# Kernel optimization log

Hardware: AMD Instinct MI355X
Metric: run time of the kernel (lower is better)

Reference implementation:

```python
"""One inference step of a 1-layer hybrid streaming encoder (chunk-causal, CHUNK=64).

Layer: x -> RMSNorm -> ONE combined input projection whose columns are partitioned into
  [MLA q-latent (Q_LORA) | MLA kv-latent (KV_LORA) | MLA decoupled rotary key (ROPE_DIM) | Conformer-conv GLU input (2*CONV_CH)]
  head group A: multi-head latent attention (8 heads, compressed KV latent + shared rotary key),
                block-causal chunk mask
  head group B: Conformer convolution module (GLU -> causal depthwise conv width 31 -> LayerNorm over
                channels -> swish); its final pointwise projection is the shared output projection
  per-group output RMSNorm, concat [MLA 512 | conv 512] -> ONE output projection -> residual add
  -> RMSNorm -> SwiGLU FFN -> residual add; final RMSNorm.

Inputs:
  x_prompt        (BATCH, SEQ, D_MODEL)            first chunks, positions 0..SEQ-1
  x_sample        (DEC_BATCH, DEC_SEQ, D_MODEL)    next frames, positions PAST_LEN..PAST_LEN+DEC_SEQ-1
  cache_kv_latent (DEPTH, DEC_BATCH, PAST_LEN, KV_LORA)  normalised compressed KV latent rows
  cache_k_rope    (DEPTH, DEC_BATCH, PAST_LEN, ROPE_DIM) rotated decoupled rotary key rows
  state_conv      (DEPTH, DEC_BATCH, CONV_W-1, CONV_CH)  last 30 GLU-output rows (depthwise conv input)
  then the weights.
Returns the tuple
  (y_prompt      (BATCH, SEQ, D_MODEL),
   y_sample      (DEC_BATCH, DEC_SEQ, D_MODEL),
   new_kv_prompt (DEPTH, BATCH, SEQ, KV_LORA),
   new_kr_prompt (DEPTH, BATCH, SEQ, ROPE_DIM),
   new_cv_prompt (DEPTH, BATCH, CONV_W-1, CONV_CH),
   new_kv_sample (DEPTH, DEC_BATCH, DEC_SEQ, KV_LORA),
   new_kr_sample (DEPTH, DEC_BATCH, DEC_SEQ, ROPE_DIM),
   new_cv_sample (DEPTH, DEC_BATCH, CONV_W-1, CONV_CH))
"""
import math
import jax, jax.numpy as jnp
from jax import lax

D_MODEL = 1024
BATCH = 8
SEQ = 2048
DEPTH = 1
DEC_BATCH = 16
DEC_SEQ = 16
PAST_LEN = 4096

CHUNK = 64
Q_BLOCK = 128
MIX_WIDTH = D_MODEL
MLA_HEADS = 8
NOPE_DIM = 64
ROPE_DIM = 32
V_DIM = 64
MLA_WIDTH = MLA_HEADS * V_DIM
Q_LORA = 384
KV_LORA = 256
ROPE_THETA = 10000.0
ATTN_SCALE = 1.0 / math.sqrt(NOPE_DIM + ROPE_DIM)
CONV_CH = MIX_WIDTH - MLA_WIDTH
CONV_W = 31
CONV_STATE = CONV_W - 1
D_FF = -(-8 * D_MODEL // (3 * 256)) * 256
IN_WIDTH = Q_LORA + KV_LORA + ROPE_DIM + 2 * CONV_CH
EPS = 1e-6


def rms_norm(x, g):
    xf = x.astype(jnp.float32)
    y = xf * lax.rsqrt(jnp.mean(xf * xf, axis=-1, keepdims=True) + EPS)
    return y.astype(x.dtype) * g


def layer_norm(x, g, b):
    xf = x.astype(jnp.float32)
    mu = jnp.mean(xf, axis=-1, keepdims=True)
    xc = xf - mu
    y = xc * lax.rsqrt(jnp.mean(xc * xc, axis=-1, keepdims=True) + EPS)
    return y.astype(x.dtype) * g + b


def rope_angles(pos):
    inv = 1.0 / (ROPE_THETA ** (jnp.arange(0, ROPE_DIM, 2, dtype=jnp.float32) / ROPE_DIM))
    ang = pos.astype(jnp.float32)[:, None] * inv[None, :]
    return jnp.cos(ang), jnp.sin(ang)


def apply_rope(x, cos, sin):
    xf = x.astype(jnp.float32)
    x1, x2 = xf[..., : ROPE_DIM // 2], xf[..., ROPE_DIM // 2:]
    return jnp.concatenate([x1 * cos - x2 * sin, x2 * cos + x1 * sin], axis=-1).astype(x.dtype)


def latent_attend(q_lat, q_pe, c_kv, k_pe, mask):
    s = (jnp.einsum('bqhc,bkc->bhqk', q_lat, c_kv)
         + jnp.einsum('bqhr,bkr->bhqk', q_pe, k_pe)).astype(jnp.float32) * ATTN_SCALE
    if mask is not None:
        s = jnp.where(mask, s, -1e30)
    p = jax.nn.softmax(s, axis=-1).astype(c_kv.dtype)
    return jnp.einsum('bhqk,bkc->bqhc', p, c_kv)


def token_mixers(hn, pos, ckv_past, kpe_past, conv_past,
                 w_in, g_q, w_uq, g_kv, w_uk, w_uv, w_dw, b_dw, g_cn, b_cn, g_om, g_oc, w_out):
    B, S, _ = hn.shape
    proj = hn @ w_in
    cq, ckv, kpe, conv_in = jnp.split(
        proj, [Q_LORA, Q_LORA + KV_LORA, Q_LORA + KV_LORA + ROPE_DIM], axis=-1)
    cos, sin = rope_angles(pos)
    q = (rms_norm(cq, g_q) @ w_uq).reshape(B, S, MLA_HEADS, NOPE_DIM + ROPE_DIM)
    q_nope, q_pe = q[..., :NOPE_DIM], q[..., NOPE_DIM:]
    q_pe = apply_rope(q_pe, cos[:, None, :], sin[:, None, :])
    q_lat = jnp.einsum('bshd,chd->bshc', q_nope, w_uk)
    ckv = rms_norm(ckv, g_kv)
    kpe = apply_rope(kpe, cos, sin)
    a, gate = jnp.split(conv_in, 2, axis=-1)
    u = a * jax.nn.sigmoid(gate)
    if ckv_past is None:
        nb = S // Q_BLOCK
        k_chunk = jnp.arange(S) // CHUNK

        def block(args):
            qi, ql, qp = args
            q_chunk = (qi * Q_BLOCK + jnp.arange(Q_BLOCK)) // CHUNK
            mask = k_chunk[None, :] <= q_chunk[:, None]
            return latent_attend(ql, qp, ckv, kpe, mask)

        qlb = q_lat.reshape(B, nb, Q_BLOCK, MLA_HEADS, KV_LORA).swapaxes(0, 1)
        qpb = q_pe.reshape(B, nb, Q_BLOCK, MLA_HEADS, ROPE_DIM).swapaxes(0, 1)
        o_lat = lax.map(block, (jnp.arange(nb), qlb, qpb))
        o_lat = o_lat.swapaxes(0, 1).reshape(B, S, MLA_HEADS, KV_LORA)
        conv_full = jnp.pad(u, ((0, 0), (CONV_STATE, 0), (0, 0)))
    else:
        keys_c = jnp.concatenate([ckv_past, ckv], axis=1)
        keys_r = jnp.concatenate([kpe_past, kpe], axis=1)
        o_lat = latent_attend(q_lat, q_pe, keys_c, keys_r, None)
        conv_full = jnp.concatenate([conv_past, u], axis=1)
    o_mla = jnp.einsum('bshc,chd->bshd', o_lat, w_uv).reshape(B, S, MLA_WIDTH)
    dw = lax.conv_general_dilated(conv_full, w_dw[:, None, :], (1,), 'VALID',
                                  dimension_numbers=('NWC', 'WIO', 'NWC'),
                                  feature_group_count=CONV_CH) + b_dw
    conv_out = jax.nn.silu(layer_norm(dw, g_cn, b_cn))
    mixed = jnp.concatenate([rms_norm(o_mla, g_om), rms_norm(conv_out, g_oc)], axis=-1) @ w_out
    new_conv = conv_full[:, -CONV_STATE:]
    return mixed, ckv, kpe, new_conv


def encoder_layer(x, pos, ckv_past, kpe_past, conv_past, ln_mix, ln_ffn, w_gate, w_up, w_down, mix_params):
    mixed, ckv, kpe, new_conv = token_mixers(rms_norm(x, ln_mix), pos, ckv_past, kpe_past, conv_past, *mix_params)
    h = x + mixed
    f = rms_norm(h, ln_ffn)
    h = h + (jax.nn.silu(f @ w_gate) * (f @ w_up)) @ w_down
    return h, ckv, kpe, new_conv


def setup_inputs(seed: int = 0) -> dict:
    key = jax.random.key(seed)
    ks = jax.random.split(key, 32)
    n = lambda k, shape, s: jax.random.normal(k, shape, jnp.float32) * s
    gain = lambda k, shape: 1.0 + 0.05 * jax.random.normal(k, shape, jnp.float32)
    return {
        "x_prompt": n(ks[0], (BATCH, SEQ, D_MODEL), 1.0),
        "x_sample": n(ks[1], (DEC_BATCH, DEC_SEQ, D_MODEL), 1.0),
        "cache_kv_latent": n(ks[2], (DEPTH, DEC_BATCH, PAST_LEN, KV_LORA), 1.0),
        "cache_k_rope": n(ks[3], (DEPTH, DEC_BATCH, PAST_LEN, ROPE_DIM), 1.0),
        "state_conv": n(ks[4], (DEPTH, DEC_BATCH, CONV_STATE, CONV_CH), 0.5),
        "ln_mix": gain(ks[5], (DEPTH, D_MODEL)),
        "w_in": n(ks[6], (DEPTH, D_MODEL, IN_WIDTH), D_MODEL ** -0.5),
        "g_q": gain(ks[7], (DEPTH, Q_LORA)),
        "w_uq": n(ks[8], (DEPTH, Q_LORA, MLA_HEADS * (NOPE_DIM + ROPE_DIM)), Q_LORA ** -0.5),
        "g_kv": gain(ks[9], (DEPTH, KV_LORA)),
        "w_uk": n(ks[10], (DEPTH, KV_LORA, MLA_HEADS, NOPE_DIM), KV_LORA ** -0.5),
        "w_uv": n(ks[11], (DEPTH, KV_LORA, MLA_HEADS, V_DIM), KV_LORA ** -0.5),
        "w_dw": n(ks[12], (DEPTH, CONV_W, CONV_CH), CONV_W ** -0.5),
        "b_dw": n(ks[13], (DEPTH, CONV_CH), 0.02),
        "g_cn": gain(ks[14], (DEPTH, CONV_CH)),
        "b_cn": n(ks[15], (DEPTH, CONV_CH), 0.02),
        "g_om": gain(ks[16], (DEPTH, MLA_WIDTH)),
        "g_oc": gain(ks[17], (DEPTH, CONV_CH)),
        "w_out": n(ks[18], (DEPTH, MIX_WIDTH, D_MODEL), MIX_WIDTH ** -0.5),
        "ln_ffn": gain(ks[19], (DEPTH, D_MODEL)),
        "w_gate": n(ks[20], (DEPTH, D_MODEL, D_FF), D_MODEL ** -0.5),
        "w_up": n(ks[21], (DEPTH, D_MODEL, D_FF), D_MODEL ** -0.5),
        "w_down": n(ks[22], (DEPTH, D_FF, D_MODEL), D_FF ** -0.5),
        "g_final": gain(ks[23], (D_MODEL,)),
    }


def reference(x_prompt, x_sample, cache_kv_latent, cache_k_rope, state_conv,
              ln_mix, w_in, g_q, w_uq, g_kv, w_uk, w_uv, w_dw, b_dw, g_cn, b_cn, g_om, g_oc,
              w_out, ln_ffn, w_gate, w_up, w_down, g_final):
    past_len = cache_kv_latent.shape[2]
    pos_p = jnp.arange(x_prompt.shape[1])
    pos_s = past_len + jnp.arange(x_sample.shape[1])
    hp, hs = x_prompt, x_sample
    kv_p, kr_p, cv_p, kv_s, kr_s, cv_s = [], [], [], [], [], []
    for l in range(DEPTH):
        mix_params = (w_in[l], g_q[l], w_uq[l], g_kv[l], w_uk[l], w_uv[l], w_dw[l], b_dw[l],
                      g_cn[l], b_cn[l], g_om[l], g_oc[l], w_out[l])
        hp, a, b, c = encoder_layer(hp, pos_p, None, None, None, ln_mix[l], ln_ffn[l],
                                    w_gate[l], w_up[l], w_down[l], mix_params)
        kv_p.append(a); kr_p.append(b); cv_p.append(c)
        hs, a, b, c = encoder_layer(hs, pos_s, cache_kv_latent[l], cache_k_rope[l], state_conv[l],
                                    ln_mix[l], ln_ffn[l], w_gate[l], w_up[l], w_down[l], mix_params)
        kv_s.append(a); kr_s.append(b); cv_s.append(c)
    y_prompt = rms_norm(hp, g_final)
    y_sample = rms_norm(hs, g_final)
    return (y_prompt, y_sample,
            jnp.stack(kv_p), jnp.stack(kr_p), jnp.stack(cv_p),
            jnp.stack(kv_s), jnp.stack(kr_s), jnp.stack(cv_s))
```

## Files before the change

### kernel.hip

```cpp
#include <hip/hip_runtime.h>
#include <hip/hip_bf16.h>
#include <cstdio>
#include <cstdint>
#include <cmath>
#define LAS __attribute__((address_space(3)))
#define GAS __attribute__((address_space(1)))

constexpr int DM = 1024, NBATCH = 8, SEQ = 2048, SBATCH = 16, SSEQ = 16, PAST = 4096;
constexpr int TP = NBATCH * SEQ, TS = SBATCH * SSEQ, T = TP + TS;
constexpr int QL = 384, KVL = 256, RD = 32, CC = 512, INW = 1696, NH = 8, DFF = 2816, CW = 31, CST = 30;
constexpr int N1 = 1792, NQ = 768, NKV = 1024, NGU = 2 * DFF;
constexpr float EPS = 1e-6f;
constexpr float QSCALE = 0.10206207261596575f * 1.4426950408889634f;
constexpr int NPOS = SEQ + SSEQ;
constexpr size_t O_Y = 0, O_KVP = (size_t)T * DM, O_KRP = O_KVP + (size_t)TP * KVL, O_CVP = O_KRP + (size_t)TP * RD,
                 O_KVS = O_CVP + (size_t)NBATCH * CST * CC, O_KRS = O_KVS + (size_t)TS * KVL, O_CVS = O_KRS + (size_t)TS * RD, O_END = O_CVS + (size_t)SBATCH * CST * CC;
__device__ __forceinline__ int posidx(int row) { return row < TP ? (row & (SEQ - 1)) : SEQ + ((row - TP) & (SSEQ - 1)); }

namespace pg8 {
#define PG8_LAS __attribute__((address_space(3)))
typedef unsigned short bf16_t;
typedef short bf16x8 __attribute__((ext_vector_type(8)));
typedef float f32x4 __attribute__((ext_vector_type(4)));
typedef unsigned u32x4 __attribute__((ext_vector_type(4)));
constexpr int BM = 256, BK = 64, HALF = 128, HTB = HALF * BK * 2  , STAGE_BYTES = 8 * HTB, NXCD = 8, WGM = 8;

__host__ __device__ __forceinline__ int lds_byte(int r, int c) { const int st = (r >> 4) * 2 + (c >> 5), rr = r & 15, cc = c & 31, ob = rr * 64 + cc * 2; return st * 1024 + (ob ^ (((ob >> 9) & 1) << 5)); }
__host__ __device__ __forceinline__ void stage_rc(int b, int& R, int& C) { const int st = b / 1024, sb = b % 1024, swz = sb ^ (((sb >> 9) & 1) << 5); R = (st >> 1) * 16 + swz / 64; C = (st & 1) * 32 + (swz % 64) / 2; }
__host__ __device__ __forceinline__ int perm32(int rho) { const int n = rho >> 4, i = rho & 15; return 8 * (i >> 2) + 4 * n + (i & 3); }

struct Unit { int pm, pn, kt0, nt, kind; };
struct Gemm { const bf16_t* A; const bf16_t* Bt; int M, N, K; };

struct StaticOrder {
    int nM, nN, nwg, G, c;
    __host__ __device__ void init(int M, int N, int G_, int c_) { nM = M / BM; nN = N / BM; nwg = nM * nN; G = G_; c = c_; }
    __host__ __device__ bool next(int i, Unit& u) const {
        const long L = (long)i * G + c; if (L >= nwg) return false;
        int wgid = (int)L; { const int q = nwg / NXCD, r = nwg % NXCD, xcd = wgid % NXCD, off = wgid / NXCD; wgid = (xcd < r ? xcd * (q + 1) : r * (q + 1) + (xcd - r) * q) + off; }
        const int nig = WGM * nN, gid = wgid / nig, fm = gid * WGM, gsz = (nM - fm) < WGM ? (nM - fm) : WGM;
        u.pm = fm + ((wgid % nig) % gsz); u.pn = (wgid % nig) / gsz; u.kt0 = 0; u.nt = 0; u.kind = 0; return true;
    }
    __device__ __forceinline__ void a_ready(const Unit&) const {}
    __device__ __forceinline__ void done(const Unit&) const {}
};


__device__ __forceinline__ unsigned cvt_pk_bf16(float lo, float hi) { unsigned r; asm volatile("v_cvt_pk_bf16_f32 %0, %1, %2" : "=v"(r) : "v"(lo), "v"(hi)); return r; }
__device__ __forceinline__ u32x4 pack8(f32x4 a, f32x4 b) { u32x4 w; w.x = cvt_pk_bf16(a[0], a[1]); w.y = cvt_pk_bf16(a[2], a[3]); w.z = cvt_pk_bf16(b[0], b[1]); w.w = cvt_pk_bf16(b[2], b[3]); return w; }
__device__ __forceinline__ float sq4(f32x4 v) { return (v[0] * v[0] + v[1] * v[1]) + (v[2] * v[2] + v[3] * v[3]); }
__device__ __forceinline__ float sigm(float x) { return __builtin_amdgcn_rcpf(1.f + __builtin_amdgcn_exp2f(-1.4426950408889634f * x)); }
__device__ __forceinline__ f32x4 sigm4(f32x4 x) { return (f32x4){sigm(x[0]), sigm(x[1]), sigm(x[2]), sigm(x[3])}; }
__device__ __forceinline__ void rope4(const float* tab, f32x4& x1, f32x4& x2) {
    const f32x4 t0 = *(const f32x4*)tab, t1 = *(const f32x4*)(tab + 4);
    const f32x4 c = {t0[0], t0[2], t1[0], t1[2]}, s = {t0[1], t0[3], t1[1], t1[3]};
    const f32x4 y1 = x1 * c - x2 * s, y2 = x2 * c + x1 * s; x1 = y1; x2 = y2;
}

struct EpiBf16 {
    static constexpr bool PERM = true, AFTER_DRAIN = false, HAS_INIT = false;
    bf16_t* O; int ldc; int split_cols; size_t split_stride;
    __device__ __forceinline__ void operator()(const f32x4 (&acc)[2][2][4][2], const Unit& u, int wr, int wc, int fr, int fq) const {
        const int row0 = u.pm * BM + wr * 64 + fr; int colt = u.pn * BM; bf16_t* base = O;
        if (split_cols) { const int t = colt / split_cols; base += (size_t)t * split_stride; colt -= t * split_cols; }
        const int col0 = colt + wc * 32 + 8 * fq;
#pragma unroll
        for (int ai = 0; ai < 2; ++ai)
#pragma unroll
            for (int m = 0; m < 4; ++m) { bf16_t* rowp = base + (size_t)(row0 + ai * HALF + m * 16) * ldc + col0;
#pragma unroll
                for (int bj = 0; bj < 2; ++bj) *(u32x4*)(rowp + bj * HALF) = pack8(acc[ai][bj][m][0], acc[ai][bj][m][1]); }
    }
};

struct EpiProj {
    static constexpr bool PERM = true, AFTER_DRAIN = false, HAS_INIT = false;
    bf16_t *CKVN, *CQ, *KPE, *U; float* out; float* ssq_q; const float* g_kv; const float* rope; PG8_LAS float* ex;
    __device__ __forceinline__ void operator()(const f32x4 (&acc)[2][2][4][2], const Unit& u, int wr, int wc, int fr, int fq) const {
        const bool smp = (u.pm == TP / BM);
        const int rl0 = wr * 64 + fr;
        if (u.pn == 0) {
#pragma unroll
            for (int ai = 0; ai < 2; ++ai)
#pragma unroll
                for (int m = 0; m < 4; ++m) { float s = 0.f;
#pragma unroll
                    for (int bj = 0; bj < 2; ++bj) s += sq4(acc[ai][bj][m][0]) + sq4(acc[ai][bj][m][1]);
                    s += __shfl_xor(s, 16); s += __shfl_xor(s, 32);
                    if (fq == 0) ex[(ai * HALF + rl0 + m * 16) * 4 + wc] = s; }
            asm volatile("s_waitcnt lgkmcnt(0)" ::: "memory"); __builtin_amdgcn_s_barrier(); asm volatile("" ::: "memory");
            const int c0 = wc * 32 + 8 * fq;
            f32x4 g[2][2];
#pragma unroll
            for (int bj = 0; bj < 2; ++bj)
#pragma unroll
                for (int n = 0; n < 2; ++n) g[bj][n] = *(const f32x4*)(g_kv + c0 + bj * HALF + 4 * n);
            float* okv = smp ? out + O_KVS : out + O_KVP + (size_t)u.pm * BM * KVL;
#pragma unroll
            for (int ai = 0; ai < 2; ++ai)
#pragma unroll
                for (int m = 0; m < 4; ++m) { const int rl = ai * HALF + rl0 + m * 16; const f32x4 e = *(const PG8_LAS f32x4*)(ex + rl * 4);
                    const float r = rsqrtf(((e[0] + e[1]) + (e[2] + e[3])) * (1.0f / KVL) + EPS);
                    float* of = okv + (size_t)rl * KVL + c0; bf16_t* ob = CKVN + ((size_t)u.pm * BM + rl) * KVL + c0;
#pragma unroll
                    for (int bj = 0; bj < 2; ++bj) { const f32x4 v0 = acc[ai][bj][m][0] * r * g[bj][0], v1 = acc[ai][bj][m][1] * r * g[bj][1];
                        *(f32x4*)(of + bj * HALF) = v0; *(f32x4*)(of + bj * HALF + 4) = v1; *(u32x4*)(ob + bj * HALF) = pack8(v0, v1); } }
        } else if (u.pn <= 2) {
            const int nbj = (u.pn == 1) ? 2 : 1;
            const int cq0 = (u.pn - 1) * BM + wc * 32 + 8 * fq;
#pragma unroll
            for (int ai = 0; ai < 2; ++ai)
#pragma unroll
                for (int m = 0; m < 4; ++m) { const size_t row = (size_t)u.pm * BM + ai * HALF + rl0 + m * 16; float s = 0.f;
#pragma unroll
                    for (int bj = 0; bj < 2; ++bj) if (bj < nbj) { const f32x4 v0 = acc[ai][bj][m][0], v1 = acc[ai][bj][m][1]; s += sq4(v0) + sq4(v1);
                        *(u32x4*)(CQ + row * QL + cq0 + bj * HALF) = pack8(v0, v1); }
                    s += __shfl_xor(s, 16); s += __shfl_xor(s, 32);
                    if (fq == 0) atomicAdd(ssq_q + row, s);
                    if (u.pn == 2 && wc == 0) { f32x4 x1 = acc[ai][1][m][0], x2 = acc[ai][1][m][1];
                        rope4(rope + ((size_t)posidx((int)row) * 16 + 4 * fq) * 2, x1, x2);
                        float* okr = smp ? out + O_KRS + (row - TP) * RD : out + O_KRP + row * RD;
                        *(f32x4*)(okr + 4 * fq) = x1; *(f32x4*)(okr + 16 + 4 * fq) = x2; *(u32x4*)(KPE + row * RD + 8 * fq) = pack8(x1, x2); } }
        } else {
            const int cu = (u.pn - 3) * HALF + wc * 32 + 8 * fq;
            const bool cvp = !smp && ((u.pm & 7) == 7);
#pragma unroll
            for (int ai = 0; ai < 2; ++ai)
#pragma unroll
                for (int m = 0; m < 4; ++m) { const int rl = ai * HALF + rl0 + m * 16; const size_t row = (size_t)u.pm * BM + rl;
                    const f32x4 u0 = acc[ai][0][m][0] * sigm4(acc[ai][1][m][0]), u1 = acc[ai][0][m][1] * sigm4(acc[ai][1][m][1]);
                    *(u32x4*)(U + row * CC + cu) = pack8(u0, u1);
                    if (smp) { const int r = rl, b = r >> 4, s = r & 15; float* o = out + O_CVS + ((size_t)b * CST + (CST - SSEQ) + s) * CC + cu; *(f32x4*)o = u0; *(f32x4*)(o + 4) = u1; }
                    else if (cvp && rl >= BM - CST) { float* o = out + O_CVP + ((size_t)(u.pm >> 3) * CST + (rl - (BM - CST))) * CC + cu; *(f32x4*)o = u0; *(f32x4*)(o + 4) = u1; } }
        }
    }
};

struct EpiQ {
    static constexpr bool PERM = true, AFTER_DRAIN = false, HAS_INIT = false;
    bf16_t* Q; const float* ssq_q; const float* rope;
    __device__ __forceinline__ void operator()(const f32x4 (&acc)[2][2][4][2], const Unit& u, int wr, int wc, int fr, int fq) const {
        float rr[2][4];
#pragma unroll
        for (int ai = 0; ai < 2; ++ai)
#pragma unroll
            for (int m = 0; m < 4; ++m) rr[ai][m] = ssq_q[(size_t)u.pm * BM + ai * HALF + wr * 64 + m * 16 + fr];
#pragma unroll
        for (int ai = 0; ai < 2; ++ai)
#pragma unroll
            for (int m = 0; m < 4; ++m) { const size_t row = (size_t)u.pm * BM + ai * HALF + wr * 64 + m * 16 + fr;
                const float rq = rsqrtf(rr[ai][m] * (1.0f / QL) + EPS) * QSCALE; const float* tab = rope + (size_t)posidx((int)row) * 32;
#pragma unroll
                for (int bj = 0; bj < 2; ++bj) { const int c0 = u.pn * BM + bj * HALF + wc * 32 + 8 * fq; const int gi = (c0 >> 3) % 12;
                    f32x4 v0 = acc[ai][bj][m][0] * rq, v1 = acc[ai][bj][m][1] * rq;
                    const int g = gi >= 8 ? gi - 8 : 0; f32x4 y1 = v0, y2 = v1; rope4(tab + g * 8, y1, y2);
                    if (gi >= 8) { v0 = y1; v1 = y2; }
                    *(u32x4*)(Q + row * NQ + c0) = pack8(v0, v1); }
                asm volatile("" ::: "memory"); }
    }
};

struct PanelSplitOrder {
    StaticOrder so; int nmini, mt;
    __device__ __forceinline__ void init(int G_, int c_, int K, int mt_, bool minis = true) { so.init(TP, DM, G_, c_); mt = mt_; nmini = minis ? 4 * (K / BK / mt_) : 0; }
    __device__ __forceinline__ bool next(int i, Unit& u) const {
        const long L = (long)i * so.G + so.c;
        if (L < so.nwg) return so.next(i, u);
        const int m = (int)(L - so.nwg); if (m >= nmini) return false;
        u.pm = TP / BM; u.pn = m & 3; u.kt0 = (m >> 2) * mt; u.nt = mt; u.kind = 1; return true;
    }
    __device__ __forceinline__ void a_ready(const Unit&) const {}
    __device__ __forceinline__ void done(const Unit&) const {}
};

struct EpiWo {
    static constexpr bool PERM = true, AFTER_DRAIN = false, HAS_INIT = true;
    const float* xp; bf16_t* HB; float* ssq_h; float* SLAB; int mt; int probe;
    __device__ __forceinline__ void init(f32x4 (&acc)[2][2][4][2], const Unit& u, int wr, int wc, int fr, int fq) const {
        const int cb = u.pn * BM + wc * 32 + 8 * fq;
        if (u.kind == 0) {
#pragma unroll
            for (int ai = 0; ai < 2; ++ai)
#pragma unroll
                for (int m = 0; m < 4; ++m) { const float* xr = xp + ((size_t)u.pm * BM + ai * HALF + wr * 64 + m * 16 + fr) * DM + cb;
#pragma unroll
                    for (int bj = 0; bj < 2; ++bj)
#pragma unroll
                        for (int n = 0; n < 2; ++n) acc[ai][bj][m][n] = *(const f32x4*)(xr + bj * HALF + 4 * n); }
        } else {
#pragma unroll
            for (int ai = 0; ai < 2; ++ai)
#pragma unroll
                for (int m = 0; m < 4; ++m)
#pragma unroll
                    for (int bj = 0; bj < 2; ++bj)
#pragma unroll
                        for (int n = 0; n < 2; ++n) acc[ai][bj][m][n] = (f32x4){0.f, 0.f, 0.f, 0.f};
        }
    }
    __device__ __forceinline__ void operator()(const f32x4 (&acc)[2][2][4][2], const Unit& u, int wr, int wc, int fr, int fq) const {
        const int cb = u.pn * BM + wc * 32 + 8 * fq;
        if (probe == 2) {
#pragma unroll
            for (int ai = 0; ai < 2; ++ai)
#pragma unroll
                for (int bj = 0; bj < 2; ++bj)
#pragma unroll
                    for (int m = 0; m < 4; ++m) asm volatile("" :: "v"(acc[ai][bj][m][0]), "v"(acc[ai][bj][m][1]));
            return; }
        if (u.kind == 0) {
#pragma unroll
            for (int ai = 0; ai < 2; ++ai)
#pragma unroll
                for (int m = 0; m < 4; ++m) { const size_t row = (size_t)u.pm * BM + ai * HALF + wr * 64 + m * 16 + fr; float s = 0.f;
#pragma unroll
                    for (int bj = 0; bj < 2; ++bj) { *(u32x4*)(HB + row * DM + cb + bj * HALF) = pack8(acc[ai][bj][m][0], acc[ai][bj][m][1]); s += sq4(acc[ai][bj][m][0]) + sq4(acc[ai][bj][m][1]); }
                    s += __shfl_xor(s, 16); s += __shfl_xor(s, 32);
                    if (fq == 0) atomicAdd(ssq_h + row, s); }
        } else { const int sl = u.kt0 / mt;
#pragma unroll
            for (int ai = 0; ai < 2; ++ai)
#pragma unroll
                for (int m = 0; m < 4; ++m) { const int rl = ai * HALF + wr * 64 + m * 16 + fr;
#pragma unroll
                    for (int bj = 0; bj < 2; ++bj) { float* sp = SLAB + ((size_t)sl * BM + rl) * DM + cb + bj * HALF; *(f32x4*)sp = acc[ai][bj][m][0]; *(f32x4*)(sp + 4) = acc[ai][bj][m][1]; } }
        }
    }
};

struct EpiGU {
    static constexpr bool PERM = true, AFTER_DRAIN = false, HAS_INIT = false;
    bf16_t* ACT; const float* ssq_h; int probe;
    __device__ __forceinline__ void operator()(const f32x4 (&acc)[2][2][4][2], const Unit& u, int wr, int wc, int fr, int fq) const {
        if (probe == 2) {
#pragma unroll
            for (int ai = 0; ai < 2; ++ai)
#pragma unroll
                for (int bj = 0; bj < 2; ++bj)
#pragma unroll
                    for (int m = 0; m < 4; ++m) asm volatile("" :: "v"(acc[ai][bj][m][0]), "v"(acc[ai][bj][m][1]));
            return; }
        const int c0 = u.pn * HALF + wc * 32 + 8 * fq;
        float rr[2][4];
#pragma unroll
        for (int ai = 0; ai < 2; ++ai)
#pragma unroll
            for (int m = 0; m < 4; ++m) rr[ai][m] = ssq_h[(size_t)u.pm * BM + ai * HALF + wr * 64 + m * 16 + fr];
#pragma unroll
        for (int ai = 0; ai < 2; ++ai)
#pragma unroll
            for (int m = 0; m < 4; ++m) { const size_t row = (size_t)u.pm * BM + ai * HALF + wr * 64 + m * 16 + fr;
                const float r = rsqrtf(rr[ai][m] * (1.0f / DM) + EPS);
                const f32x4 g0 = acc[ai][0][m][0] * r, g1 = acc[ai][0][m][1] * r, u0 = acc[ai][1][m][0] * r, u1 = acc[ai][1][m][1] * r;
                const u32x4 w = pack8(g0 * sigm4(g0) * u0, g1 * sigm4(g1) * u1);
                if (probe != 3) *(u32x4*)(ACT + row * DFF + c0) = w; else asm volatile("" :: "v"(w)); }
    }
};

struct EpiDown {
    static constexpr bool PERM = true, AFTER_DRAIN = false, HAS_INIT = true;
    bf16_t* H2; const bf16_t* HB; float* SLAB; int mt;
    __device__ __forceinline__ void init(f32x4 (&acc)[2][2][4][2], const Unit& u, int wr, int wc, int fr, int fq) const {
        const int cb = u.pn * BM + wc * 32 + 8 * fq;
        if (u.kind == 0) {
#pragma unroll
            for (int ai = 0; ai < 2; ++ai)
#pragma unroll
                for (int m = 0; m < 4; ++m) { const bf16_t* p = HB + ((size_t)u.pm * BM + ai * HALF + wr * 64 + m * 16 + fr) * DM + cb;
#pragma unroll
                    for (int bj = 0; bj < 2; ++bj) { const u32x4 h = *(const u32x4*)(p + bj * HALF);
                        acc[ai][bj][m][0] = (f32x4){__uint_as_float(h.x << 16), __uint_as_float(h.x & 0xffff0000u), __uint_as_float(h.y << 16), __uint_as_float(h.y & 0xffff0000u)};
                        acc[ai][bj][m][1] = (f32x4){__uint_as_float(h.z << 16), __uint_as_float(h.z & 0xffff0000u), __uint_as_float(h.w << 16), __uint_as_float(h.w & 0xffff0000u)}; } }
        } else {
#pragma unroll
            for (int ai = 0; ai < 2; ++ai)
#pragma unroll
                for (int m = 0; m < 4; ++m)
#pragma unroll
                    for (int bj = 0; bj < 2; ++bj)
#pragma unroll
                        for (int n = 0; n < 2; ++n) acc[ai][bj][m][n] = (f32x4){0.f, 0.f, 0.f, 0.f};
        }
    }
    __device__ __forceinline__ void operator()(const f32x4 (&acc)[2][2][4][2], const Unit& u, int wr, int wc, int fr, int fq) const {
        const int sl = u.kt0 / mt; const int cb = u.pn * BM + wc * 32 + 8 * fq;
        if (u.kind == 0) {
#pragma unroll
            for (int ai = 0; ai < 2; ++ai)
#pragma unroll
                for (int m = 0; m < 4; ++m) { bf16_t* p = H2 + ((size_t)u.pm * BM + ai * HALF + wr * 64 + m * 16 + fr) * DM + cb;
#pragma unroll
                    for (int bj = 0; bj < 2; ++bj) *(u32x4*)(p + bj * HALF) = pack8(acc[ai][bj][m][0], acc[ai][bj][m][1]); }
        } else {
#pragma unroll
            for (int ai = 0; ai < 2; ++ai)
#pragma unroll
                for (int m = 0; m < 4; ++m) { const int rl = ai * HALF + wr * 64 + m * 16 + fr;
#pragma unroll
                    for (int bj = 0; bj < 2; ++bj) { float* p = SLAB + ((size_t)sl * BM + rl) * DM + cb + bj * HALF; *(f32x4*)p = acc[ai][bj][m][0]; *(f32x4*)(p + 4) = acc[ai][bj][m][1]; } }
        }
    }
};

template <class Epi, class Sched, bool ALIGN_EPI = false, bool SP2 = false>
__device__ __forceinline__ void gemm_phase(PG8_LAS unsigned char* lds, const Gemm g, const Sched& S, const Epi& E) {
    int tid_ = threadIdx.x; asm volatile("" : "+v"(tid_));
    const int tid = tid_, wid = __builtin_amdgcn_readfirstlane(tid >> 6), lane = tid & 63, wr = wid >> 2, wc = wid & 3, fr = lane & 15, fq = lane >> 4;
    int K_ = g.K; asm volatile("" : "+s"(K_));
    const int K = K_, nt = K / BK;
    unsigned voffA[2], voffB[2];
#pragma unroll
    for (int i = 0; i < 2; ++i) { int R, C; stage_rc(tid * 16 + i * 8192, R, C); const int Rb = Epi::PERM ? ((R & ~31) + perm32(R & 31)) : R;
        voffA[i] = (unsigned)(R * K + C) * 2u; voffB[i] = (unsigned)(Rb * K + C) * 2u; }
    const size_t kstep = (size_t)(BK * 2);
    const size_t hstep = (size_t)HALF * K * 2;
    const size_t tstep = 2 * hstep;
    const unsigned ldsw = (unsigned)wid * 1024u;
    const int aoff = lds_byte(wr * 64 + fr, fq * 8), boff = lds_byte(wc * 32 + fr, fq * 8);
#define PG8_SA(b, h) (((b) * 2 + (h)) * HTB)
#define PG8_SB(b, h) ((4 + (b) * 2 + (h)) * HTB)
#define PG8_STAGE(bufoff, gbase, voff) do { _Pragma("unroll") for (int _i = 0; _i < 2; ++_i) \
        __builtin_amdgcn_global_load_lds((const unsigned*)((const char*)(gbase) + (voff)[_i]), (PG8_LAS unsigned*)(lds + (bufoff) + ldsw + _i * 8192), 16, 0, 0); } while (0)
#define PG8_LDA(dst, b, h) do { _Pragma("unroll") for (int m = 0; m < 4; ++m) _Pragma("unroll") for (int k = 0; k < 2; ++k) dst[m][k] = *(const PG8_LAS bf16x8*)(lds + PG8_SA(b, h) + aoff + m * 2048 + k * 1024); } while (0)
#define PG8_LDB(dst, b, h) do { _Pragma("unroll") for (int n = 0; n < 2; ++n) _Pragma("unroll") for (int k = 0; k < 2; ++k) dst[n][k] = *(const PG8_LAS bf16x8*)(lds + PG8_SB(b, h) + boff + n * 2048 + k * 1024); } while (0)
#define PG8_MMA(ai, bj, At, Bt) do { __builtin_amdgcn_s_setprio(1); _Pragma("unroll") for (int m = 0; m < 4; ++m) _Pragma("unroll") for (int n = 0; n < 2; ++n) _Pragma("unroll") for (int k = 0; k < 2; ++k) \
        acc[ai][bj][m][n] = __builtin_amdgcn_mfma_f32_16x16x32_bf16(Bt[n][k], At[m][k], acc[ai][bj][m][n], 0, 0, 0); __builtin_amdgcn_s_setprio(0); } while (0)
#define PG8_WAIT_V(n) asm volatile("s_waitcnt vmcnt(" #n ")" ::: "memory")
#define PG8_WAIT_L(n) asm volatile("s_waitcnt lgkmcnt(" #n ")" ::: "memory")
#define PG8_BAR __builtin_amdgcn_s_barrier()
#define PG8_SCHED __builtin_amdgcn_sched_barrier(0)
    Unit cur, nxt; int ui = 0;
    if (!S.next(0, cur)) return;
    f32x4 acc[2][2][4][2];
#define PG8_ACC_INIT(u) do { if constexpr (Epi::HAS_INIT) { int t3 = tid; asm volatile("" : "+v"(t3)); E.init(acc, (u), wr, wc, t3 & 15, (t3 >> 4) & 3); } else { \
        _Pragma("unroll") for (int a = 0; a < 2; ++a) _Pragma("unroll") for (int b = 0; b < 2; ++b) _Pragma("unroll") for (int m = 0; m < 4; ++m) _Pragma("unroll") for (int n = 0; n < 2; ++n) acc[a][b][m][n] = (f32x4){0.f, 0.f, 0.f, 0.f}; } } while (0)
    PG8_ACC_INIT(cur);
    bf16x8 At[4][2], B0[2][2], B1[2][2];
#define PG8_UA(u) ((const char*)g.A + (size_t)(u).pm * tstep + (size_t)(u).kt0 * kstep)
#define PG8_UB(u) ((const char*)g.Bt + (size_t)(u).pn * tstep + (size_t)(u).kt0 * kstep)
    const char* cA = PG8_UA(cur); const char* cB = PG8_UB(cur);
    S.a_ready(cur);
    if constexpr (SP2) {
        PG8_STAGE(PG8_SB(0, 0), cB, voffB); PG8_STAGE(PG8_SB(0, 1), cB + hstep, voffB); PG8_STAGE(PG8_SA(0, 0), cA, voffA); PG8_STAGE(PG8_SA(0, 1), cA + hstep, voffA);
        if (wr == 1) PG8_BAR;
        PG8_WAIT_V(2); PG8_BAR;
        PG8_STAGE(PG8_SB(1, 0), cB + kstep, voffB); PG8_STAGE(PG8_SA(1, 0), cA + kstep, voffA); PG8_STAGE(PG8_SB(1, 1), cB + hstep + kstep, voffB);
        PG8_WAIT_V(6); PG8_BAR;
    } else {
        PG8_STAGE(PG8_SB(0, 0), cB, voffB); PG8_STAGE(PG8_SA(0, 0), cA, voffA); PG8_STAGE(PG8_SB(0, 1), cB + hstep, voffB); PG8_STAGE(PG8_SA(0, 1), cA + hstep, voffA);
        if (wr == 1) PG8_BAR;
        PG8_WAIT_V(4); PG8_BAR;
        PG8_STAGE(PG8_SB(1, 0), cB + kstep, voffB); PG8_STAGE(PG8_SA(1, 0), cA + kstep, voffA); PG8_STAGE(PG8_SB(1, 1), cB + hstep + kstep, voffB);
        PG8_WAIT_V(6); PG8_BAR;
    }
    for (;;) {
        const bool has_next = S.next(ui + 1, nxt);
        const char* nA = has_next ? PG8_UA(nxt) : cA; const char* nB = has_next ? PG8_UB(nxt) : cB;
        const int unt = cur.nt ? cur.nt : nt;
        for (int t = 0; t < unt; t += 2) {
            const bool last = (t == unt - 2);
            const char* a1 = cA + (size_t)(t + 1) * kstep;
            const char* a2 = last ? nA : cA + (size_t)(t + 2) * kstep; const char* b2 = last ? nB : cB + (size_t)(t + 2) * kstep;
            const char* a3 = a2 + kstep; const char* b3 = b2 + kstep;
            if (last && has_next) S.a_ready(nxt);
            if constexpr (SP2) {
            PG8_LDB(B0, 0, 0); PG8_LDB(B1, 0, 1); PG8_SCHED; PG8_LDA(At, 0, 0); PG8_STAGE(PG8_SA(1, 1), a1 + hstep, voffA);
            PG8_WAIT_V(8); PG8_WAIT_L(0); PG8_BAR; PG8_MMA(0, 0, At, B0); PG8_MMA(0, 1, At, B1); PG8_BAR; PG8_SCHED;
            PG8_LDA(At, 0, 1); PG8_STAGE(PG8_SB(0, 0), b2, voffB); PG8_STAGE(PG8_SB(0, 1), b2 + hstep, voffB); PG8_STAGE(PG8_SA(0, 0), a2, voffA);
            PG8_WAIT_V(8); PG8_WAIT_L(0); PG8_BAR; PG8_MMA(1, 0, At, B0); PG8_MMA(1, 1, At, B1); PG8_BAR; PG8_SCHED;
            PG8_LDB(B0, 1, 0); PG8_LDB(B1, 1, 1); PG8_SCHED; PG8_LDA(At, 1, 0); PG8_STAGE(PG8_SA(0, 1), a2 + hstep, voffA);
            PG8_WAIT_V(8); PG8_WAIT_L(0); PG8_BAR; PG8_MMA(0, 0, At, B0); PG8_MMA(0, 1, At, B1); PG8_BAR; PG8_SCHED;
            PG8_LDA(At, 1, 1); PG8_STAGE(PG8_SB(1, 0), b3, voffB); PG8_STAGE(PG8_SB(1, 1), b3 + hstep, voffB); PG8_STAGE(PG8_SA(1, 0), a3, voffA);
            PG8_WAIT_V(8); PG8_WAIT_L(0); PG8_BAR; PG8_MMA(1, 0, At, B0); PG8_MMA(1, 1, At, B1); PG8_BAR; PG8_SCHED;
            } else {
            PG8_LDB(B0, 0, 0); PG8_SCHED; PG8_LDA(At, 0, 0); PG8_STAGE(PG8_SA(1, 1), a1 + hstep, voffA);
            PG8_WAIT_L(8); PG8_BAR; PG8_WAIT_L(0); PG8_MMA(0, 0, At, B0); PG8_BAR; PG8_SCHED;
            PG8_LDB(B1, 0, 1); PG8_STAGE(PG8_SB(0, 0), b2, voffB);
            PG8_BAR; PG8_WAIT_L(0); PG8_MMA(0, 1, At, B1); PG8_BAR;
            PG8_LDA(At, 0, 1); PG8_STAGE(PG8_SA(0, 0), a2, voffA);
            PG8_BAR; PG8_WAIT_L(0); PG8_MMA(1, 0, At, B0); PG8_BAR; PG8_SCHED;
            PG8_STAGE(PG8_SB(0, 1), b2 + hstep, voffB);
            PG8_WAIT_V(6); PG8_BAR; PG8_MMA(1, 1, At, B1); PG8_BAR;
            PG8_LDB(B0, 1, 0); PG8_SCHED; PG8_LDA(At, 1, 0); PG8_STAGE(PG8_SA(0, 1), a2 + hstep, voffA);
            PG8_WAIT_L(8); PG8_BAR; PG8_WAIT_L(0); PG8_MMA(0, 0, At, B0); PG8_BAR; PG8_SCHED;
            PG8_LDB(B1, 1, 1); PG8_STAGE(PG8_SB(1, 0), b3, voffB);
            PG8_BAR; PG8_WAIT_L(0); PG8_MMA(0, 1, At, B1); PG8_BAR;
            PG8_LDA(At, 1, 1); PG8_STAGE(PG8_SA(1, 0), a3, voffA);
            PG8_BAR; PG8_WAIT_L(0); PG8_MMA(1, 0, At, B0); PG8_BAR; PG8_SCHED;
            PG8_STAGE(PG8_SB(1, 1), b3 + hstep, voffB);
            PG8_WAIT_V(6); PG8_BAR; PG8_MMA(1, 1, At, B1); PG8_BAR;
            }
        }
        if constexpr (ALIGN_EPI) { if (wr == 0) PG8_BAR; }
        if constexpr (!Epi::AFTER_DRAIN) { int t2 = tid; asm volatile("" : "+v"(t2)); const int fr2 = t2 & 15, fq2 = (t2 >> 4) & 3;
            E(acc, cur, wr, wc, fr2, fq2); S.done(cur); }
        if (!has_next) break;
        PG8_ACC_INIT(nxt);
        cur = nxt; cA = nA; cB = nB; ++ui;
        if constexpr (ALIGN_EPI) { if (wr == 1) PG8_BAR; }
    }
    PG8_WAIT_V(0);
    if constexpr (!ALIGN_EPI) { if (wr == 0) PG8_BAR; }
    PG8_BAR;
    if constexpr (Epi::AFTER_DRAIN) { E.fused(acc, cur, wr, wc, fr, fq, lds, wid, lane); S.done(cur); }
#undef PG8_ACC_INIT
#undef PG8_UA
#undef PG8_UB
#undef PG8_SA
#undef PG8_SB
#undef PG8_STAGE
#undef PG8_LDA
#undef PG8_LDB
#undef PG8_MMA
#undef PG8_WAIT_V
#undef PG8_WAIT_L
#undef PG8_BAR
#undef PG8_SCHED
}
}
namespace att {
using bf16x8 = __attribute__((ext_vector_type(8))) short;
using s16x4 = __attribute__((ext_vector_type(4))) short;
using f32x16 = __attribute__((ext_vector_type(16))) float;
using f32x4 = __attribute__((ext_vector_type(4))) float;
using u32x4 = __attribute__((ext_vector_type(4))) unsigned;
using u32x2 = __attribute__((ext_vector_type(2))) unsigned;
typedef unsigned short bf16;
typedef LAS char* lptr;
typedef short v4i16_t __attribute__((ext_vector_type(4)));
#define SBAR() __builtin_amdgcn_sched_barrier(0)
__device__ __forceinline__ int crow(int r, int hi) { return (r & 3) + 8 * (r >> 2) + 4 * hi; }
__device__ __forceinline__ void glds16(const void* gsrc, unsigned lds_dst) { unsigned keep;
    asm volatile("s_mov_b32 %0, m0\n\ts_mov_b32 m0, %2\n\ts_nop 0\n\tglobal_load_lds_dwordx4 %1, off\n\ts_mov_b32 m0, %0" : "=&s"(keep) : "v"(gsrc), "s"(lds_dst) : "memory"); }
__device__ __forceinline__ float max3f(float a, float b, float c) { float r; asm("v_max3_f32 %0, %1, %2, %3" : "=v"(r) : "v"(a), "v"(b), "v"(c)); return r; }
__device__ __forceinline__ float max2f(float a, float b) { float r; asm("v_max_f32_e32 %0, %1, %2" : "=v"(r) : "v"(a), "v"(b)); return r; }
typedef float f32x2_t __attribute__((ext_vector_type(2))); typedef __bf16 bf16x2_t __attribute__((ext_vector_type(2)));
__device__ __forceinline__ unsigned cvtpk_s(float lo, float hi) { f32x2_t v = {lo, hi}; bf16x2_t b = __builtin_convertvector(v, bf16x2_t); return __builtin_bit_cast(unsigned, b); }
__device__ __forceinline__ unsigned short f2bf(float f) { unsigned u = __builtin_bit_cast(unsigned, f); return (unsigned short)((u + 0x7fffu + ((u >> 16) & 1u)) >> 16); }
__device__ __forceinline__ float wave_sum(float v) {
    v += __builtin_bit_cast(float, __builtin_amdgcn_update_dpp(0, __builtin_bit_cast(int, v), 0xB1, 0xF, 0xF, true));
    v += __builtin_bit_cast(float, __builtin_amdgcn_update_dpp(0, __builtin_bit_cast(int, v), 0x4E, 0xF, 0xF, true));
    v += __builtin_bit_cast(float, __builtin_amdgcn_update_dpp(0, __builtin_bit_cast(int, v), 0x141, 0xF, 0xF, true));
    v += __builtin_bit_cast(float, __builtin_amdgcn_update_dpp(0, __builtin_bit_cast(int, v), 0x140, 0xF, 0xF, true));
    { auto r = __builtin_amdgcn_permlane16_swap(__float_as_uint(v), __float_as_uint(v), false, false); v = __uint_as_float(r[0]) + __uint_as_float(r[1]); }
    { auto r = __builtin_amdgcn_permlane32_swap(__float_as_uint(v), __float_as_uint(v), false, false); v = __uint_as_float(r[0]) + __uint_as_float(r[1]); }
    return v;
}
#define WAIT_ALL_BAR() asm volatile("s_waitcnt vmcnt(0) lgkmcnt(0)\n\ts_barrier" ::: "memory")

constexpr int KSLOT = 12288, VSLOT = 8192, NKS = 2, NVS = 3;
constexpr int L_K = 0, L_V = NKS * KSLOT, L_WS = L_V + NVS * VSLOT, L_OST = L_WS + 8 * 256, L_END = L_OST + 8 * 4096;

__device__ __forceinline__ void qkt6(f32x16& p0, f32x16& p1, const char* Kslot, const bf16x8* qr, int r32, int hi) {
    const char* kb = Kslot + hi * 1024 + r32 * 16;
    const f32x16 z = f32x16{};
#pragma unroll
    for (int d0 = 0; d0 < 6; ++d0) {
        const bf16x8 b0 = *reinterpret_cast<const bf16x8*>(kb + d0 * 2048);
        const bf16x8 b1 = *reinterpret_cast<const bf16x8*>(kb + d0 * 2048 + 512);
        if (d0 == 0) { p0 = __builtin_amdgcn_mfma_f32_32x32x16_bf16(b0, qr[0], z, 0, 0, 0); p1 = __builtin_amdgcn_mfma_f32_32x32x16_bf16(b1, qr[0], z, 0, 0, 0); }
        else { p0 = __builtin_amdgcn_mfma_f32_32x32x16_bf16(b0, qr[d0], p0, 0, 0, 0); p1 = __builtin_amdgcn_mfma_f32_32x32x16_bf16(b1, qr[d0], p1, 0, 0, 0); } }
}
__device__ __forceinline__ float rowmax(const f32x16& p0, const f32x16& p1) {
    float a = max3f(p0[0], p0[1], p1[0]), b = max3f(p0[2], p0[3], p1[1]); a = max3f(a, p1[2], p1[3]);
#pragma unroll
    for (int r = 4; r < 16; r += 4) { a = max3f(a, p0[r], p0[r + 1]); b = max3f(b, p0[r + 2], p0[r + 3]); a = max3f(a, p1[r], p1[r + 1]); b = max3f(b, p1[r + 2], p1[r + 3]); }
    const float m = max2f(a, b);
    auto rr = __builtin_amdgcn_permlane32_swap(__float_as_uint(m), __float_as_uint(m), false, false);
    return max2f(__uint_as_float(rr[0]), __uint_as_float(rr[1]));
}
__device__ __forceinline__ void pv(f32x16* o, int vb, bf16x8 pa0, bf16x8 pa1, bf16x8 pa2, bf16x8 pa3) {
#pragma unroll
    for (int d0 = 0; d0 < 2; ++d0) { s16x4 lo[4], hi[4];
#pragma unroll
        for (int ks = 0; ks < 4; ++ks) {
            asm volatile("ds_read_b64_tr_b16 %0,%1 offset:%c2" : "=&v"(lo[ks]) : "v"(vb), "i"(d0 * 4096 + ks * 1024) : "memory");
            asm volatile("ds_read_b64_tr_b16 %0,%1 offset:%c2" : "=&v"(hi[ks]) : "v"(vb), "i"(d0 * 4096 + ks * 1024 + 512) : "memory"); }
        asm volatile("s_waitcnt lgkmcnt(0)" ::: "memory"); SBAR();
#define PK(k) (bf16x8){lo[k][0], lo[k][1], lo[k][2], lo[k][3], hi[k][0], hi[k][1], hi[k][2], hi[k][3]}
        o[d0] = __builtin_amdgcn_mfma_f32_32x32x16_bf16(pa0, PK(0), o[d0], 0, 0, 0);
        o[d0] = __builtin_amdgcn_mfma_f32_32x32x16_bf16(pa1, PK(1), o[d0], 0, 0, 0);
        o[d0] = __builtin_amdgcn_mfma_f32_32x32x16_bf16(pa2, PK(2), o[d0], 0, 0, 0);
        o[d0] = __builtin_amdgcn_mfma_f32_32x32x16_bf16(pa3, PK(3), o[d0], 0, 0, 0);
#undef PK
    }
}

__device__ __forceinline__ void prompt_unit(int b, int h, int qb, const bf16* Q, const bf16* __restrict__ KN, const bf16* __restrict__ KPE, const bf16* __restrict__ V, bf16* O, char* shm) {
    int tid_ = threadIdx.x; asm volatile("" : "+v"(tid_)); const int tid = tid_, lane = tid & 63, r32 = lane & 31, hi = lane >> 5; const int wid = __builtin_amdgcn_readfirstlane(tid >> 6);
    const long rowbase = (long)b * SEQ; const int q0 = qb * 256;
    const bf16* Qw = Q + (rowbase + q0 + wid * 32) * NQ + h * 96;
    const unsigned lds0 = (unsigned)(uintptr_t)shm;
    float* wsf = (float*)(shm + L_WS) + wid * 64;
    const bf16* ksrc = KN + (rowbase + lane) * 512 + h * 64 + wid * 8;
    const bf16* psrc = KPE + (rowbase + lane) * RD + (wid & 3) * 8;
    const bf16* vsrc = V + (rowbase + 16 * (wid & 3) + (lane >> 2)) * 512 + h * 64 + (wid >> 2) * 32 + (lane & 3) * 8;
    const unsigned kdst = lds0 + L_K + wid * 1024, pdst = lds0 + L_K + (8 + (wid & 3)) * 1024, vdst = lds0 + L_V + wid * 1024;
#define DMA_KV(t, ks, vs) do { glds16(ksrc + (long)(t) * 64 * 512, (unsigned)__builtin_amdgcn_readfirstlane(kdst + (ks) * KSLOT)); \
        if (wid < 4) glds16(psrc + (long)(t) * 64 * RD, (unsigned)__builtin_amdgcn_readfirstlane(pdst + (ks) * KSLOT)); \
        glds16(vsrc + (long)(t) * 64 * 512, (unsigned)__builtin_amdgcn_readfirstlane(vdst + (vs) * VSLOT)); } while (0)
    const int vb0 = (int)(lds0 + L_V) + ((lane >> 4) & 1) * 32 + (lane & 3) * 8 + (4 * hi + ((lane & 15) >> 2)) * 64;
    const char* Kbase = shm + L_K;
    const int NT = 4 * qb + 4, nvis = 4 * qb + (wid >> 1) + 1;
    DMA_KV(0, 0, 0);
    bf16x8 qr[6];
#pragma unroll
    for (int d0 = 0; d0 < 6; ++d0) qr[d0] = *reinterpret_cast<const bf16x8*>(&Qw[(long)r32 * NQ + d0 * 16 + hi * 8]);
    float m = -1e30f, l = 0.f; f32x16 o[2]; o[0] = f32x16{}; o[1] = f32x16{};
    f32x16 p0, p1;
    WAIT_ALL_BAR();
#define SM_PV(vs) do { const float rm = rowmax(p0, p1); \
        const float mn = __builtin_fmaxf(m, rm); const float f = __builtin_amdgcn_exp2f(m - mn); m = mn; float sacc = 0.f; \
        _Pragma("unroll") for (int r = 0; r < 16; ++r) { p0[r] = __builtin_amdgcn_exp2f(p0[r] - mn); p1[r] = __builtin_amdgcn_exp2f(p1[r] - mn); sacc += p0[r] + p1[r]; } \
        l = l * f + sacc; \
        if (__any(f != 1.0f)) { if (hi == 0) wsf[r32] = f; asm volatile("s_waitcnt lgkmcnt(0)" ::: "memory"); \
            _Pragma("unroll") for (int r = 0; r < 16; ++r) { const float fr_ = wsf[crow(r, hi)]; o[0][r] *= fr_; o[1][r] *= fr_; } } \
        const u32x4 pw0 = {cvtpk_s(p0[0], p0[1]), cvtpk_s(p0[2], p0[3]), cvtpk_s(p0[4], p0[5]), cvtpk_s(p0[6], p0[7])}; \
        const u32x4 pw1 = {cvtpk_s(p0[8], p0[9]), cvtpk_s(p0[10], p0[11]), cvtpk_s(p0[12], p0[13]), cvtpk_s(p0[14], p0[15])}; \
        const u32x4 pw2 = {cvtpk_s(p1[0], p1[1]), cvtpk_s(p1[2], p1[3]), cvtpk_s(p1[4], p1[5]), cvtpk_s(p1[6], p1[7])}; \
        const u32x4 pw3 = {cvtpk_s(p1[8], p1[9]), cvtpk_s(p1[10], p1[11]), cvtpk_s(p1[12], p1[13]), cvtpk_s(p1[14], p1[15])}; \
        pv(o, vb0 + (vs) * VSLOT, __builtin_bit_cast(bf16x8, pw0), __builtin_bit_cast(bf16x8, pw1), __builtin_bit_cast(bf16x8, pw2), __builtin_bit_cast(bf16x8, pw3)); } while (0)
    int ks = 0, vs = 0, vsp = 0;
    if (wid < 4) {
        for (int t = 0; t < NT; ++t) {
            const int vsn = (vs == NVS - 1) ? 0 : vs + 1;
            if (t + 1 < NT) DMA_KV(t + 1, ks ^ 1, vsn);
            if (t < nvis) { qkt6(p0, p1, Kbase + ks * KSLOT, qr, r32, hi); SM_PV(vs); }
            WAIT_ALL_BAR();
            ks ^= 1; vs = vsn;
        }
    } else {
        for (int t = 0; t < NT; ++t) {
            const int vsn = (vs == NVS - 1) ? 0 : vs + 1;
            if (t + 1 < NT) DMA_KV(t + 1, ks ^ 1, vsn);
            if (t >= 1 && t - 1 < nvis) SM_PV(vsp);
            if (t < nvis) qkt6(p0, p1, Kbase + ks * KSLOT, qr, r32, hi);
            WAIT_ALL_BAR();
            ks ^= 1; vsp = vs; vs = vsn;
        }
        if (NT - 1 < nvis) SM_PV(vsp);
    }
#undef SM_PV
    { auto rr = __builtin_amdgcn_permlane32_swap(__float_as_uint(l), __float_as_uint(l), false, false); l = __uint_as_float(rr[0]) + __uint_as_float(rr[1]); }
    if (hi == 0) wsf[32 + r32] = l;
    asm volatile("s_waitcnt lgkmcnt(0)" ::: "memory");
    float rli[16];
#pragma unroll
    for (int r = 0; r < 16; ++r) rli[r] = __builtin_amdgcn_rcpf(wsf[32 + crow(r, hi)]);
    bf16* Ow = O + (rowbase + q0 + wid * 32) * 512 + h * 64;
    { bf16* stg = (bf16*)(shm + L_OST) + wid * 2048;
#pragma unroll
        for (int r = 0; r < 16; ++r) { const int orow = crow(r, hi);
#pragma unroll
            for (int d0 = 0; d0 < 2; ++d0) stg[orow * 64 + d0 * 32 + r32] = f2bf(o[d0][r] * rli[r]); }
        asm volatile("s_waitcnt lgkmcnt(0)" ::: "memory");
#pragma unroll
        for (int i = 0; i < 4; ++i) { const int row = i * 8 + (lane >> 3), ch = lane & 7; const u32x4 v = *(const u32x4*)(stg + row * 64 + ch * 8); *(u32x4*)(Ow + (long)row * 512 + ch * 8) = v; } }
    asm volatile("s_waitcnt lgkmcnt(0)\n\ts_barrier" ::: "memory");
#undef DMA_KV
}

constexpr int DQS = 592, D_QL = 0, D_KT = 128 * DQS, D_END = D_KT + 64 * DQS;
__device__ __forceinline__ void decode_unit(int b, int sp, const bf16* Q, const bf16* __restrict__ WUKn, const float* __restrict__ cache_kv, const float* __restrict__ cache_kr,
                                            const bf16* __restrict__ CKVN, const bf16* __restrict__ KPE, const bf16* __restrict__ Wkv_t, float* PART, float* ML, lptr shm) {
    int tid_ = threadIdx.x; asm volatile("" : "+v"(tid_)); const int tid = tid_, lane = tid & 63, fr = lane & 15, g = lane >> 4; const int w = __builtin_amdgcn_readfirstlane(tid >> 6);
    const lptr QLp = shm + D_QL, KTp = shm + D_KT;
    const float* kc = cache_kv + ((size_t)b * PAST + (size_t)sp * 256) * KVL; const float* kr = cache_kr + ((size_t)b * PAST + (size_t)sp * 256) * RD;
    f32x4 pre[9];
#define DEC_LOAD(t) do { const float* kc_ = kc + (size_t)(t) * 64 * KVL + tid * 4; _Pragma("unroll") for (int i_ = 0; i_ < 8; ++i_) pre[i_] = *(const f32x4*)(kc_ + i_ * 2048); \
        pre[8] = *(const f32x4*)(kr + (size_t)(t) * 64 * RD + tid * 4); } while (0)
#define DEC_STORE() do { _Pragma("unroll") for (int i_ = 0; i_ < 8; ++i_) { u32x2 w_; w_.x = cvtpk_s(pre[i_][0], pre[i_][1]); w_.y = cvtpk_s(pre[i_][2], pre[i_][3]); \
            *(LAS u32x2*)(KTp + ((tid >> 6) + 8 * i_) * DQS + (tid & 63) * 8) = w_; } \
        { const int a_ = tid & 7; u32x2 w_; w_.x = cvtpk_s(pre[8][0], pre[8][1]); w_.y = cvtpk_s(pre[8][2], pre[8][3]); \
            *(LAS u32x2*)(KTp + (tid >> 3) * DQS + 512 + 16 * (a_ & 3) + 8 * (a_ >> 2)) = w_; } } while (0)
    DEC_LOAD(0);
    __syncthreads();
    const bf16* qrow = Q + ((size_t)TP + b * SSEQ + fr) * NQ + w * 96;
    *(LAS u32x4*)(QLp + (16 * w + fr) * DQS + 512 + 16 * g) = *(const u32x4*)(qrow + 64 + 8 * g);
    { const bf16x8 qf0 = *(const bf16x8*)(qrow + 8 * g), qf1 = *(const bf16x8*)(qrow + 32 + 8 * g);
#pragma unroll 4
        for (int cb = 0; cb < 16; ++cb) { const bf16* wr_ = WUKn + (size_t)(16 * cb + fr) * 512 + w * 64 + 8 * g;
            f32x4 a = {0.f, 0.f, 0.f, 0.f};
            a = __builtin_amdgcn_mfma_f32_16x16x32_bf16(*(const bf16x8*)wr_, qf0, a, 0, 0, 0);
            a = __builtin_amdgcn_mfma_f32_16x16x32_bf16(*(const bf16x8*)(wr_ + 32), qf1, a, 0, 0, 0);
            u32x2 w_; w_.x = cvtpk_s(a[0], a[1]); w_.y = cvtpk_s(a[2], a[3]);
            *(LAS u32x2*)(QLp + (16 * w + fr) * DQS + (16 * cb + 4 * g) * 2) = w_; } }
    DEC_STORE();
    __syncthreads();
    const int NT = 4 + (sp == 15 ? 1 : 0);
    float m = -1e30f, l = 0.f; f32x4 o[16];
#pragma unroll
    for (int cb = 0; cb < 16; ++cb) o[cb] = (f32x4){0.f, 0.f, 0.f, 0.f};
    for (int t = 0; t < NT; ++t) {
        if (t + 1 < 4) DEC_LOAD(t + 1);
        f32x4 s[4];
#pragma unroll
        for (int kb = 0; kb < 4; ++kb) s[kb] = (f32x4){0.f, 0.f, 0.f, 0.f};
#pragma unroll
        for (int ds = 0; ds < 9; ++ds) { const bf16x8 qf = *(const LAS bf16x8*)(QLp + (16 * w + fr) * DQS + (32 * ds + 8 * g) * 2);
#pragma unroll
            for (int kb = 0; kb < 4; ++kb) { const bf16x8 kf = *(const LAS bf16x8*)(KTp + (16 * kb + fr) * DQS + (32 * ds + 8 * g) * 2);
                s[kb] = __builtin_amdgcn_mfma_f32_16x16x32_bf16(kf, qf, s[kb], 0, 0, 0); } }
        if (t == 4) { s[1] = (f32x4){-1e30f, -1e30f, -1e30f, -1e30f}; s[2] = s[1]; s[3] = s[1]; }
        float rm = __builtin_fmaxf(__builtin_fmaxf(s[0][0], s[0][1]), __builtin_fmaxf(s[0][2], s[0][3]));
#pragma unroll
        for (int kb = 1; kb < 4; ++kb) rm = __builtin_fmaxf(rm, __builtin_fmaxf(__builtin_fmaxf(s[kb][0], s[kb][1]), __builtin_fmaxf(s[kb][2], s[kb][3])));
        rm = __builtin_fmaxf(rm, __shfl_xor(rm, 16)); rm = __builtin_fmaxf(rm, __shfl_xor(rm, 32));
        const float mn = __builtin_fmaxf(m, rm), f = __builtin_amdgcn_exp2f(m - mn); m = mn;
        float ls = 0.f;
#pragma unroll
        for (int kb = 0; kb < 4; ++kb)
#pragma unroll
            for (int i = 0; i < 4; ++i) { s[kb][i] = __builtin_amdgcn_exp2f(s[kb][i] - mn); ls += s[kb][i]; }
        l = l * f + ls;
#pragma unroll
        for (int cb = 0; cb < 16; ++cb) o[cb] *= f;
        u32x4 pw[2];
#pragma unroll
        for (int s2 = 0; s2 < 2; ++s2) pw[s2] = (u32x4){cvtpk_s(s[2 * s2][0], s[2 * s2][1]), cvtpk_s(s[2 * s2][2], s[2 * s2][3]), cvtpk_s(s[2 * s2 + 1][0], s[2 * s2 + 1][1]), cvtpk_s(s[2 * s2 + 1][2], s[2 * s2 + 1][3])};
#pragma unroll
        for (int cb = 0; cb < 16; ++cb)
#pragma unroll
            for (int s2 = 0; s2 < 2; ++s2) { const lptr va = KTp + (32 * s2 + 4 * g + (fr >> 2)) * DQS + (16 * cb + 4 * (fr & 3)) * 2;
                const s16x4 lo = __builtin_bit_cast(s16x4, __builtin_amdgcn_ds_read_tr16_b64_v4i16((LAS v4i16_t*)va));
                const s16x4 hh = __builtin_bit_cast(s16x4, __builtin_amdgcn_ds_read_tr16_b64_v4i16((LAS v4i16_t*)(va + 16 * DQS)));
                const bf16x8 vf = {lo[0], lo[1], lo[2], lo[3], hh[0], hh[1], hh[2], hh[3]};
                o[cb] = __builtin_amdgcn_mfma_f32_16x16x32_bf16(vf, __builtin_bit_cast(bf16x8, pw[s2]), o[cb], 0, 0, 0); }
        __syncthreads();
        if (t + 1 < NT) {
            if (t + 1 < 4) { DEC_STORE(); }
            else {
                for (int idx = tid; idx < 16 * 36; idx += 512) { const int key = idx / 36, ch = idx - key * 36; const size_t row = (size_t)TP + b * SSEQ + key;
                    const u32x4 v = (ch < 32) ? *(const u32x4*)(CKVN + row * KVL + ch * 8) : *(const u32x4*)(KPE + row * RD + (ch - 32) * 8);
                    *(LAS u32x4*)(KTp + key * DQS + ch * 16) = v; }
                for (int idx = tid; idx < 48 * 37; idx += 512) { const int key = 16 + idx / 37, ch = idx % 37; *(LAS u32x4*)(KTp + key * DQS + ch * 16) = (u32x4){0u, 0u, 0u, 0u}; }
            }
        }
        __syncthreads();
    }
    l += __shfl_xor(l, 16); l += __shfl_xor(l, 32);
    f32x4 y[4];
#pragma unroll
    for (int db = 0; db < 4; ++db) y[db] = (f32x4){0.f, 0.f, 0.f, 0.f};
#pragma unroll
    for (int ks = 0; ks < 8; ++ks) { const u32x4 ob = {cvtpk_s(o[2 * ks][0], o[2 * ks][1]), cvtpk_s(o[2 * ks][2], o[2 * ks][3]), cvtpk_s(o[2 * ks + 1][0], o[2 * ks + 1][1]), cvtpk_s(o[2 * ks + 1][2], o[2 * ks + 1][3])};
#pragma unroll
        for (int db = 0; db < 4; ++db) { const bf16* wrow = Wkv_t + (size_t)(512 + 64 * w + 16 * db + fr) * KVL + 32 * ks + 4 * g;
            const u32x2 w0 = *(const u32x2*)wrow, w1 = *(const u32x2*)(wrow + 16); const u32x4 wa = {w0.x, w0.y, w1.x, w1.y};
            y[db] = __builtin_amdgcn_mfma_f32_16x16x32_bf16(__builtin_bit_cast(bf16x8, wa), __builtin_bit_cast(bf16x8, ob), y[db], 0, 0, 0); } }
    const size_t prow = ((size_t)(b * 16 + sp) * 128 + 16 * w + fr);
#pragma unroll
    for (int db = 0; db < 4; ++db) *(f32x4*)(PART + prow * 64 + 16 * db + 4 * g) = y[db];
    if (g == 0) { ML[prow * 2] = m; ML[prow * 2 + 1] = l; }
#undef DEC_LOAD
#undef DEC_STORE
}

constexpr int M_UH = 0, M_WDW = 62 * 1024, M_END = M_WDW + 31 * 2048;
template <int NR, bool COMBINE> __device__ __forceinline__ void mix_rows(lptr UH, const LAS float* WDW, int lrow0, size_t grow0, const float* bdw, const float* gcn, const float* bcn,
                                                           const bf16* __restrict__ OMLA, bf16* MIX, int lane, const float* PART = nullptr, const float* ML = nullptr) {
    u32x4 om[NR];
#pragma unroll
    for (int r = 0; r < NR; ++r) om[r] = COMBINE ? (u32x4){0u, 0u, 0u, 0u} : *(const u32x4*)(OMLA + (grow0 + r) * 512 + 8 * lane);
    float acc[NR][8];
#pragma unroll
    for (int r = 0; r < NR; ++r)
#pragma unroll
        for (int e = 0; e < 8; ++e) acc[r][e] = bdw[e];
    f32x4 wl[NR][2];
#pragma unroll
    for (int r = 0; r < NR; ++r) { wl[r][0] = (f32x4){0.f, 0.f, 0.f, 0.f}; wl[r][1] = wl[r][0]; }
#pragma unroll 1
    for (int i0 = 0; i0 < NR + CW - 1; i0 += NR) {
#pragma unroll
        for (int ii = 0; ii < NR; ++ii) { const int i = i0 + ii; const int iw = i < CW ? i : CW - 1, iu = i < NR + CW - 1 ? i : NR + CW - 2;
            const f32x4 wa_ = *(const LAS f32x4*)(WDW + iw * 512 + 8 * lane), wb_ = *(const LAS f32x4*)(WDW + iw * 512 + 8 * lane + 4);
            const float keep = i < CW ? 1.0f : 0.0f; wl[ii][0] = wa_ * keep; wl[ii][1] = wb_ * keep;
            const u32x4 uv = *(const LAS u32x4*)(UH + (lrow0 + iu) * 1024 + 16 * lane);
            const float f0 = __uint_as_float(uv.x << 16), f1 = __uint_as_float(uv.x & 0xffff0000u), f2 = __uint_as_float(uv.y << 16), f3 = __uint_as_float(uv.y & 0xffff0000u),
                        f4 = __uint_as_float(uv.z << 16), f5 = __uint_as_float(uv.z & 0xffff0000u), f6 = __uint_as_float(uv.w << 16), f7 = __uint_as_float(uv.w & 0xffff0000u);
#pragma unroll
            for (int r = 0; r < NR; ++r) { const f32x4 wa = wl[(ii - r + NR) % NR][0], wb = wl[(ii - r + NR) % NR][1];
                acc[r][0] += f0 * wa[0]; acc[r][1] += f1 * wa[1]; acc[r][2] += f2 * wa[2]; acc[r][3] += f3 * wa[3];
                acc[r][4] += f4 * wb[0]; acc[r][5] += f5 * wb[1]; acc[r][6] += f6 * wb[2]; acc[r][7] += f7 * wb[3]; } }
    }
#pragma unroll
    for (int r = 0; r < NR; ++r) {
        float s = 0.f;
#pragma unroll
        for (int e = 0; e < 8; ++e) s += acc[r][e];
        const float mu = wave_sum(s) * (1.0f / CC);
        float q = 0.f;
#pragma unroll
        for (int e = 0; e < 8; ++e) { acc[r][e] -= mu; q += acc[r][e] * acc[r][e]; }
        const float rs = rsqrtf(wave_sum(q) * (1.0f / CC) + EPS);
        float q2 = 0.f;
#pragma unroll
        for (int e = 0; e < 8; ++e) { const float ln = acc[r][e] * rs * gcn[e] + bcn[e]; const float co = ln * __builtin_amdgcn_rcpf(1.f + __builtin_amdgcn_exp2f(-1.4426950408889634f * ln)); acc[r][e] = co; q2 += co * co; }
        const float r2 = rsqrtf(wave_sum(q2) * (1.0f / CC) + EPS);
        const size_t row = grow0 + r;
        u32x4 ov; ov.x = cvtpk_s(acc[r][0] * r2, acc[r][1] * r2); ov.y = cvtpk_s(acc[r][2] * r2, acc[r][3] * r2); ov.z = cvtpk_s(acc[r][4] * r2, acc[r][5] * r2); ov.w = cvtpk_s(acc[r][6] * r2, acc[r][7] * r2);
        *(u32x4*)(MIX + row * DM + 512 + 8 * lane) = ov;
        float x[8];
        if constexpr (COMBINE) { const int srow = (int)(row - TP), bb = srow >> 4, tok = srow & 15, hh = lane >> 3, d0 = 8 * (lane & 7);
            float mv[16], lv[16], M = -1e30f;
#pragma unroll
            for (int s2 = 0; s2 < 16; ++s2) { const size_t pr = ((size_t)(bb * 16 + s2) * 128 + 16 * hh + tok); mv[s2] = ML[pr * 2]; lv[s2] = ML[pr * 2 + 1]; M = __builtin_fmaxf(M, mv[s2]); }
            f32x4 a0 = {0.f, 0.f, 0.f, 0.f}, a1 = a0; float L = 0.f;
#pragma unroll
            for (int sh = 0; sh < 2; ++sh) {
#pragma unroll
                for (int s3 = 0; s3 < 8; ++s3) { const int s2 = 8 * sh + s3; const size_t pr = ((size_t)(bb * 16 + s2) * 128 + 16 * hh + tok); const float wgt = __builtin_amdgcn_exp2f(mv[s2] - M);
                    L += wgt * lv[s2]; a0 += *(const f32x4*)(PART + pr * 64 + d0) * wgt; a1 += *(const f32x4*)(PART + pr * 64 + d0 + 4) * wgt; }
                asm volatile("" ::: "memory"); }
            const float rl = 1.0f / L;
            x[0] = a0[0] * rl; x[1] = a0[1] * rl; x[2] = a0[2] * rl; x[3] = a0[3] * rl; x[4] = a1[0] * rl; x[5] = a1[1] * rl; x[6] = a1[2] * rl; x[7] = a1[3] * rl;
        } else { const u32x4 o4 = om[r];
            x[0] = __uint_as_float(o4.x << 16); x[1] = __uint_as_float(o4.x & 0xffff0000u); x[2] = __uint_as_float(o4.y << 16); x[3] = __uint_as_float(o4.y & 0xffff0000u);
            x[4] = __uint_as_float(o4.z << 16); x[5] = __uint_as_float(o4.z & 0xffff0000u); x[6] = __uint_as_float(o4.w << 16); x[7] = __uint_as_float(o4.w & 0xffff0000u); }
        float q3 = 0.f;
#pragma unroll
        for (int e = 0; e < 8; ++e) q3 += x[e] * x[e];
        const float r3 = rsqrtf(wave_sum(q3) * (1.0f / 512.0f) + EPS);
        u32x4 o2; o2.x = cvtpk_s(x[0] * r3, x[1] * r3); o2.y = cvtpk_s(x[2] * r3, x[3] * r3); o2.z = cvtpk_s(x[4] * r3, x[5] * r3); o2.w = cvtpk_s(x[6] * r3, x[7] * r3);
        *(u32x4*)(MIX + row * DM + 8 * lane) = o2;
    }
}
#undef SBAR
}

constexpr int NWAVES = 8;
#ifndef MK_N_LAUNCHES
#define MK_N_LAUNCHES 1
#endif
constexpr int NPHASE = 11;
#ifndef MK_DUP
#define MK_DUP 0
#endif
constexpr int N_LAUNCHES = MK_N_LAUNCHES;

constexpr size_t MiB = 1u << 20;
constexpr size_t WS_CTL = 0, CTL_ZERO_BYTES = 512 * 1024;
constexpr size_t WS_W1 = 1 * MiB, WS_WQ = 5 * MiB, WS_WKV = 6 * MiB, WS_WO = 7 * MiB, WS_WGU = 9 * MiB, WS_WD = 20 * MiB, WS_WUKN = 25 * MiB + 512 * 1024, WS_ROPE = 26 * MiB;
constexpr size_t WS_XN = 27 * MiB, WS_MIX = WS_XN, WS_CQ = 60 * MiB, WS_CKVN = 73 * MiB, WS_KPE = 82 * MiB, WS_U = 84 * MiB, WS_Q = 101 * MiB, WS_ACT = 27 * MiB;
constexpr size_t WS_H2 = 126 * MiB;
constexpr size_t WS_SLAB6 = 208 * MiB, WS_SLAB8 = 212 * MiB;
constexpr int MT6 = 4, MT8 = 4;
constexpr size_t WS_KN = 126 * MiB, WS_V = 142 * MiB, WS_OMLA = 158 * MiB, WS_HB = 175 * MiB, WS_PART = 208 * MiB, WS_ML = 240 * MiB, WS_END = 241 * MiB;
static_assert(WS_W1 + (size_t)N1 * DM * 2 <= WS_WQ && WS_WQ + (size_t)NQ * QL * 2 <= WS_WKV && WS_WKV + (size_t)NKV * KVL * 2 <= WS_WO && WS_WO + (size_t)DM * DM * 2 <= WS_WGU &&
              WS_WGU + (size_t)NGU * DM * 2 <= WS_WD && WS_WD + (size_t)DM * DFF * 2 <= WS_WUKN && WS_WUKN + (size_t)KVL * 512 * 2 <= WS_ROPE && WS_ROPE + (size_t)NPOS * 16 * 8 <= WS_XN, "weight map");
static_assert(WS_XN + (size_t)T * DM * 2 <= WS_CQ && WS_CQ + (size_t)T * QL * 2 <= WS_CKVN && WS_CKVN + (size_t)T * KVL * 2 <= WS_KPE && WS_KPE + (size_t)T * RD * 2 <= WS_U &&
              WS_U + (size_t)T * CC * 2 <= WS_Q && WS_Q + (size_t)T * NQ * 2 <= WS_KN && WS_ACT + (size_t)T * DFF * 2 <= WS_KN && WS_KN + (size_t)TP * 512 * 2 <= WS_V &&
              WS_V + (size_t)TP * 512 * 2 <= WS_OMLA && WS_OMLA + (size_t)T * 512 * 2 <= WS_HB && WS_HB + (size_t)T * DM * 2 <= WS_PART && WS_PART + (size_t)256 * 128 * 256 * 4 <= WS_ML &&
              WS_ML + (size_t)256 * 128 * 2 * 4 <= WS_END, "activation map");
constexpr int CW_TMO = 0, CW_CODE = 1, CW_BAR = 4096, CW_CNT6 = 8192, CW_SSQ_Q = 16384, CW_SSQ_H = CW_SSQ_Q + T;
static_assert((size_t)(CW_SSQ_H + T) * 4 <= CTL_ZERO_BYTES, "CTL words inside the memset region");
constexpr int RING_OFF = 0, RING_BYTES = 131072, EX_OFF = RING_BYTES, LDSCTL_OFF = EX_OFF + 4096, MISC_OFF = LDSCTL_OFF + 320, LDS_BYTES = 147456;
static_assert(MISC_OFF + 128 <= LDS_BYTES && att::L_END <= RING_BYTES && att::D_END <= RING_BYTES && att::M_END <= RING_BYTES, "LDS map");

typedef unsigned short bf16;
typedef unsigned v4u __attribute__((ext_vector_type(4)));
typedef float f32x4 __attribute__((ext_vector_type(4)));
typedef GAS unsigned gu32;
#define RLX_AGENT __ATOMIC_RELAXED, __HIP_MEMORY_SCOPE_AGENT
#define LDS_WAIT() asm volatile("s_waitcnt lgkmcnt(0)" ::: "memory")
#define VM_WAIT() asm volatile("s_waitcnt vmcnt(0)" ::: "memory")
__device__ __forceinline__ unsigned f2bf(float f) { unsigned u = __builtin_bit_cast(unsigned, f); return (u + 0x7fffu + ((u >> 16) & 1u)) >> 16; }
__device__ __forceinline__ unsigned pk2(float lo, float hi) { return f2bf(lo) | (f2bf(hi) << 16); }

#define XB_TMO      128
#define XB_XCNT(j)  (256  + 64 * (j))
#define XB_XSUB(j)  (1280 + 64 * (j))
#define XB_XGEN(j)  (2304 + 64 * (j))
#define XB_TOP      3328
#define XB_TOPGEN   3392
#define XCD_BAR_WORDS 3456
#define XB_SPIN_CAP (1u << 18)

__device__ __forceinline__ unsigned xb_ld(unsigned* p)              { return __hip_atomic_load(p, __ATOMIC_RELAXED, __HIP_MEMORY_SCOPE_AGENT); }
__device__ __forceinline__ unsigned xb_add(unsigned* p, unsigned v) { return __hip_atomic_fetch_add(p, v, __ATOMIC_RELAXED, __HIP_MEMORY_SCOPE_AGENT); }
__device__ __forceinline__ unsigned xb_xcc_id() { return (unsigned)__builtin_amdgcn_s_getreg((3 << 11) | 20) & 0xFu; }
#define XB_SPIN(cond, bar) do { unsigned _sp = 0; while (cond) { __builtin_amdgcn_s_sleep(1); \
    if ((++_sp & 255u) == 0u) { if (xb_ld(&(bar)[XB_TMO])) break; if (_sp > XB_SPIN_CAP) { atomicAdd(&(bar)[XB_TMO], 1u); break; } } } } while (0)

struct XcdBarrier {
    unsigned* bar; unsigned x;
    volatile LAS unsigned* st;
};

__device__ __forceinline__ XcdBarrier xcd_barrier_post(unsigned* bar, volatile LAS unsigned* st) {
    XcdBarrier b; b.bar = bar; b.x = xb_xcc_id(); b.st = st;
    if (threadIdx.x == 0) (void)xb_add(&bar[XB_XCNT(b.x)], 1u);
    return b;
}
__device__ __forceinline__ void xcd_barrier_complete(unsigned* bar, unsigned x, unsigned& nloc, unsigned& nx) {
    const unsigned G = gridDim.x * gridDim.y * gridDim.z;
    unsigned sum, cnt, mine, sp = 0u;
    for (;;) {
        sum = 0u; cnt = 0u; mine = 0u;
#pragma unroll
        for (unsigned j = 0; j < 16; ++j) { const unsigned c = xb_ld(&bar[XB_XCNT(j)]); sum += c; cnt += (c > 0u) ? 1u : 0u; mine = (j == x) ? c : mine; }
        if (sum == G) break;
        __builtin_amdgcn_s_sleep(1);
        if ((++sp & 255u) == 0u) { if (xb_ld(&bar[XB_TMO])) break; if (sp > XB_SPIN_CAP) { atomicAdd(&bar[XB_TMO], 1u); break; } }
    }
    nloc = mine > 0u ? mine : 1u; nx = cnt > 0u ? cnt : 1u;
}

__device__ __forceinline__ void xcd_barrier(const XcdBarrier& b) {
    asm volatile("s_waitcnt vmcnt(0)" ::: "memory");
    __syncthreads();
    if (threadIdx.x == 0) {
        unsigned* bar = b.bar;
        __builtin_amdgcn_s_waitcnt(0);
        unsigned nloc = b.st[0], nx = b.st[1];
        if (nloc == 0u) { xcd_barrier_complete(bar, b.x, nloc, nx); b.st[0] = nloc; b.st[1] = nx; }
        const unsigned old = xb_add(&bar[XB_XSUB(b.x)], 1u);
        const unsigned gen = old / nloc;
        if (old + 1u == (gen + 1u) * nloc) {
            __builtin_amdgcn_fence(__ATOMIC_RELEASE, "agent");
            asm volatile("s_waitcnt vmcnt(0)" ::: "memory");
            const unsigned og = xb_add(&bar[XB_TOP], 1u);
            const unsigned tg = og / nx;
            if (og + 1u == (tg + 1u) * nx) xb_add(&bar[XB_TOPGEN], 1u);
            else XB_SPIN(xb_ld(&bar[XB_TOPGEN]) == tg, bar);
            __builtin_amdgcn_fence(__ATOMIC_ACQUIRE, "agent");
            xb_add(&bar[XB_XGEN(b.x)], 1u);
            asm volatile("s_waitcnt vmcnt(0)" ::: "memory");
        } else {
            XB_SPIN(xb_ld(&bar[XB_XGEN(b.x)]) == gen, bar);
            __builtin_amdgcn_fence(__ATOMIC_ACQUIRE, "agent");
            asm volatile("s_waitcnt vmcnt(0)" ::: "memory");
        }
    }
    __syncthreads();
}


template <class Src> __device__ __forceinline__ void p0_transpose_item(const Src& S, int K, bf16* WT, LAS float* scr, int item, int lane) {
    const int nblk = Src::N / 32, kb = item / nblk, nb = item % nblk, k0 = 64 * kb, n0 = 32 * nb;
#pragma unroll 8
    for (int i = 0; i < 32; ++i) { const int kk = 2 * i + (lane >> 5); scr[kk * 33 + (lane & 31)] = S.load(k0 + kk, n0 + (lane & 31)); }
    LDS_WAIT(); asm volatile("" ::: "memory");
    const int c = lane & 7;
#pragma unroll
    for (int j = 0; j < 4; ++j) { const int n = (lane >> 3) + 8 * j; const LAS float* s = scr + (8 * c) * 33 + n;
        v4u o; o.x = pk2(s[0 * 33], s[1 * 33]); o.y = pk2(s[2 * 33], s[3 * 33]); o.z = pk2(s[4 * 33], s[5 * 33]); o.w = pk2(s[6 * 33], s[7 * 33]);
        *(GAS v4u*)(WT + (size_t)(n0 + n) * K + k0 + 8 * c) = o; }
    LDS_WAIT(); asm volatile("" ::: "memory");
}
struct SrcW1 { static constexpr int N = N1; const float* w;
    __device__ __forceinline__ float load(int k, int n) const { int col;
        if (n < 256) col = QL + n;
        else if (n < 640) col = n - 256;
        else if (n < 672) { const int p = n - 640; col = QL + KVL + ((p >> 2) & 1) * 16 + 4 * (p >> 3) + (p & 3); }
        else if (n < 768) return 0.f;
        else { const int q = (n - 768) & 255, t = (n - 768) >> 8; col = QL + KVL + RD + ((q >> 7) ? CC : 0) + 128 * t + (q & 127); }
        return w[(size_t)k * INW + col]; } };
struct SrcWq { static constexpr int N = NQ; const float* w; const float* g;
    __device__ __forceinline__ float load(int k, int n) const { const int h = n / 96, r = n - h * 96; int col = h * 96 + r;
        if (r >= 64) { const int p = r - 64; col = h * 96 + 64 + ((p >> 2) & 1) * 16 + 4 * (p >> 3) + (p & 3); }
        return w[(size_t)k * NQ + col] * g[k]; } };
struct SrcWkv { static constexpr int N = NKV; const float* w;
    __device__ __forceinline__ float load(int k, int n) const { return w[(size_t)k * 512 + (n & 511)]; } };
struct SrcWo { static constexpr int N = DM; const float* w; const float* g;
    __device__ __forceinline__ float load(int k, int n) const { return w[(size_t)k * DM + n] * g[k & 511]; } };
struct SrcWgu { static constexpr int N = NGU; const float* w; const float* ln;
    __device__ __forceinline__ float load(int k, int n) const { const int t = n >> 8, q = n & 255, j = 128 * t + (q & 127); return w[(size_t)k * DFF + j] * ln[k]; } };
struct SrcWd { static constexpr int N = DM; const float* w;
    __device__ __forceinline__ float load(int k, int n) const { return w[(size_t)k * DM + n]; } };

__device__ __forceinline__ void rms_row(const float* xrow, const float* g, bf16* out_bf, float* out_f32, int lane, const float* slab = nullptr, int nslab = 0, const bf16* hbrow = nullptr) {
    const GAS f32x4* xr = (const GAS f32x4*)xrow + lane; const GAS f32x4* gr = (const GAS f32x4*)g + lane;
    f32x4 v[4]; float s = 0.f;
    if (hbrow) {
#pragma unroll
        for (int j = 0; j < 4; ++j) { const unsigned long long h = ((const GAS unsigned long long*)hbrow + lane)[64 * j]; const unsigned lo = (unsigned)h, hi = (unsigned)(h >> 32);
            v[j] = (f32x4){__uint_as_float(lo << 16), __uint_as_float(lo & 0xffff0000u), __uint_as_float(hi << 16), __uint_as_float(hi & 0xffff0000u)}; }
    } else {
#pragma unroll
        for (int j = 0; j < 4; ++j) v[j] = xr[64 * j];
    }
    if (slab) for (int sl = 0; sl < nslab; ++sl) { const GAS f32x4* sr = (const GAS f32x4*)(slab + (size_t)sl * 256 * DM) + lane;
#pragma unroll
        for (int j = 0; j < 4; ++j) v[j] += sr[64 * j]; }
#pragma unroll
    for (int j = 0; j < 4; ++j) s += (v[j].x * v[j].x + v[j].y * v[j].y) + (v[j].z * v[j].z + v[j].w * v[j].w);
    const float r = rsqrtf(att::wave_sum(s) * (1.0f / DM) + EPS);
#pragma unroll
    for (int j = 0; j < 4; ++j) { const f32x4 o = v[j] * r * gr[64 * j];
        if (out_bf) { GAS unsigned long long* o8 = (GAS unsigned long long*)out_bf + lane; o8[64 * j] = (unsigned long long)pk2(o.x, o.y) | ((unsigned long long)pk2(o.z, o.w) << 32); }
        else ((GAS f32x4*)out_f32 + lane)[64 * j] = o; }
}

struct Args { const float* in[24]; float* out; unsigned char* ws; int ph_lo, ph_hi; };
__global__ void __launch_bounds__(NWAVES * 64, 2) mk_fwd(Args args) {
    extern __shared__ __attribute__((aligned(16))) unsigned char lds[];
    LAS unsigned char* const ldsp = (LAS unsigned char*)lds;
    volatile LAS unsigned* const MISC = (volatile LAS unsigned*)(ldsp + MISC_OFF);
    const int tid0 = threadIdx.x, wave = __builtin_amdgcn_readfirstlane(tid0 >> 6);
#define PHASE_IDS() int tid = tid0; asm volatile("" : "+v"(tid)); const int lane = tid & 63; const int gtid = (int)blockIdx.x * (NWAVES * 64) + tid; (void)lane; (void)gtid
    const int G = gridDim.x; const int vcu = (G % 8 == 0) ? ((int)blockIdx.x % 8) * (G / 8) + (int)blockIdx.x / 8 : (int)blockIdx.x;
    unsigned char* const ws = args.ws; float* const out = args.out;
    gu32* const ctl = (gu32*)(ws + WS_CTL);
    const float *x_p = args.in[0], *x_s = args.in[1], *cache_kv = args.in[2], *cache_kr = args.in[3], *st_conv = args.in[4], *ln_mix = args.in[5], *w_in = args.in[6], *g_q = args.in[7],
                *w_uq = args.in[8], *g_kv = args.in[9], *w_uk = args.in[10], *w_uv = args.in[11], *w_dw = args.in[12], *b_dw = args.in[13], *g_cn = args.in[14], *b_cn = args.in[15],
                *g_om = args.in[16], *g_oc = args.in[17], *w_out = args.in[18], *ln_ffn = args.in[19], *w_gate = args.in[20], *w_up = args.in[21], *w_down = args.in[22], *g_final = args.in[23];
    bf16 *W1t = (bf16*)(ws + WS_W1), *Wq_t = (bf16*)(ws + WS_WQ), *Wkv_t = (bf16*)(ws + WS_WKV), *Wo_t = (bf16*)(ws + WS_WO), *Wgu_t = (bf16*)(ws + WS_WGU), *Wd_t = (bf16*)(ws + WS_WD), *WUKn = (bf16*)(ws + WS_WUKN);
    float* ROPE = (float*)(ws + WS_ROPE);
    bf16 *XN = (bf16*)(ws + WS_XN), *MIX = (bf16*)(ws + WS_MIX), *CQ = (bf16*)(ws + WS_CQ), *CKVN = (bf16*)(ws + WS_CKVN), *KPE = (bf16*)(ws + WS_KPE), *U = (bf16*)(ws + WS_U), *Q = (bf16*)(ws + WS_Q),
         *ACT = (bf16*)(ws + WS_ACT), *KN = (bf16*)(ws + WS_KN), *V = (bf16*)(ws + WS_V), *OMLA = (bf16*)(ws + WS_OMLA), *HB = (bf16*)(ws + WS_HB);
    float *PART = (float*)(ws + WS_PART), *ML = (float*)(ws + WS_ML), *SSQ_Q = (float*)(ws + WS_CTL) + CW_SSQ_Q, *SSQ_H = (float*)(ws + WS_CTL) + CW_SSQ_H, *Y = out + O_Y;

    for (int u = tid0; u < (LDS_BYTES - LDSCTL_OFF) / 4; u += NWAVES * 64) ((LAS unsigned*)(ldsp + LDSCTL_OFF))[u] = 0u;
    __syncthreads();
    XcdBarrier bar; bar.bar = (unsigned*)(ctl + CW_BAR); bar.x = 0; bar.st = nullptr;
    if (N_LAUNCHES != NPHASE) bar = xcd_barrier_post((unsigned*)(ctl + CW_BAR), MISC + 8);
#define GRID_BAR() do { if (N_LAUNCHES == NPHASE) { if (tid0 == 0) __hip_atomic_store(ctl + CW_TMO, 0xBADBA0u, RLX_AGENT); } else { xcd_barrier(bar); } } while (0)
    const int lo = args.ph_lo, hi = args.ph_hi;
#define IN(k) (lo <= (k) && (k) < hi)
#define BOTH(k) (IN(k) && IN((k) + 1))
    const int gw = vcu * NWAVES + wave, NGW = G * NWAVES, NGT = G * NWAVES * 64;

    for (int rep_ = 0; rep_ < 1 + ((MK_DUP >> 0) & 1); ++rep_)
    if (IN(0)) {
        PHASE_IDS();
        LAS float* scr = (LAS float*)(ldsp + RING_OFF + wave * 16384);
        constexpr int I_1 = (DM / 64) * (N1 / 32), I_Q = (QL / 64) * (NQ / 32), I_KV = (KVL / 64) * (NKV / 32), I_O = (DM / 64) * (DM / 32), I_GU = (DM / 64) * (NGU / 32), I_D = (DFF / 64) * (DM / 32);
        constexpr int NITEMS = I_1 + I_Q + I_KV + I_O + I_GU + I_D;
        for (int it = gw; it < NITEMS; it += NGW) {
            int r = it;
            if (r < I_1) { p0_transpose_item(SrcW1{w_in}, DM, W1t, scr, r, lane); continue; } r -= I_1;
            if (r < I_Q) { p0_transpose_item(SrcWq{w_uq, g_q}, QL, Wq_t, scr, r, lane); continue; } r -= I_Q;
            if (r < I_KV) { const bool second = (r % (NKV / 32)) * 32 >= 512; p0_transpose_item(SrcWkv{second ? w_uv : w_uk}, KVL, Wkv_t, scr, r, lane); continue; } r -= I_KV;
            if (r < I_O) { const bool second = (r / (DM / 32)) * 64 >= 512; p0_transpose_item(SrcWo{w_out, second ? g_oc : g_om}, DM, Wo_t, scr, r, lane); continue; } r -= I_O;
            if (r < I_GU) { const bool up = (((r % (NGU / 32)) * 32) & 255) >= 128; p0_transpose_item(SrcWgu{up ? w_up : w_gate, ln_ffn}, DM, Wgu_t, scr, r, lane); continue; } r -= I_GU;
            p0_transpose_item(SrcWd{w_down}, DFF, Wd_t, scr, r, lane);
        }
        for (int m = gw; m < T; m += NGW) rms_row(m < TP ? x_p + (size_t)m * DM : x_s + (size_t)(m - TP) * DM, ln_mix, XN + (size_t)m * DM, nullptr, lane);
        for (int i = gtid; i < NPOS * 16; i += NGT) { const int pi = i >> 4, fi = i & 15; const int pos = pi < SEQ ? pi : PAST + (pi - SEQ);
            const double ang = (double)pos * exp2(-(double)fi * 0.8304820237218406);
            ROPE[2 * i] = (float)cos(ang); ROPE[2 * i + 1] = (float)sin(ang); }
        for (int i = gtid; i < KVL * 512 / 4; i += NGT) { const f32x4 v = *(const f32x4*)(w_uk + (size_t)i * 4); *(unsigned long long*)(WUKn + (size_t)i * 4) = (unsigned long long)pk2(v.x, v.y) | ((unsigned long long)pk2(v.z, v.w) << 32); }
        for (int i = gtid; i < SBATCH * (CST - SSEQ) * CC / 4; i += NGT) { const int c4 = i % (CC / 4), r = (i / (CC / 4)) % (CST - SSEQ), b = i / ((CC / 4) * (CST - SSEQ));
            *(f32x4*)(out + O_CVS + ((size_t)b * CST + r) * CC + c4 * 4) = *(const f32x4*)(st_conv + ((size_t)b * CST + SSEQ + r) * CC + c4 * 4); }
        if (BOTH(0)) GRID_BAR();
        if ((MK_DUP >> 20) & 1) { GRID_BAR(); GRID_BAR(); GRID_BAR(); GRID_BAR(); }
    }
    if (IN(1)) {
        pg8::Gemm g{XN, W1t, T, N1, DM}; pg8::StaticOrder S; S.init(T, N1, G, (int)blockIdx.x);
        if ((MK_DUP >> 1) & 1) { pg8::EpiProj Ed{CKVN, CQ, KPE, U, out, (float*)(ws + WS_ML), g_kv, ROPE, (LAS float*)(ldsp + EX_OFF)};
            pg8::gemm_phase<pg8::EpiProj, pg8::StaticOrder, true, true>(ldsp + RING_OFF, g, S, Ed); GRID_BAR(); }
        pg8::EpiProj E{CKVN, CQ, KPE, U, out, SSQ_Q, g_kv, ROPE, (LAS float*)(ldsp + EX_OFF)};
        pg8::gemm_phase<pg8::EpiProj, pg8::StaticOrder, true, true>(ldsp + RING_OFF, g, S, E);
        if (BOTH(1)) GRID_BAR();
    }
    for (int rep_ = 0; rep_ < 1 + ((MK_DUP >> 2) & 1); ++rep_)
    if (IN(2)) {
        { pg8::Gemm g{CQ, Wq_t, T, NQ, QL}; pg8::StaticOrder S; S.init(T, NQ, G, (int)blockIdx.x);
          pg8::EpiQ E{Q, SSQ_Q, ROPE};
          pg8::gemm_phase<pg8::EpiQ, pg8::StaticOrder, true, true>(ldsp + RING_OFF, g, S, E); }
        { pg8::Gemm g{CKVN, Wkv_t, TP, NKV, KVL}; pg8::StaticOrder S; S.init(TP, NKV, G, (int)blockIdx.x);
          pg8::EpiBf16 E{KN, 512, 512, (size_t)(WS_V - WS_KN) / 2};
          pg8::gemm_phase<pg8::EpiBf16, pg8::StaticOrder, true, true>(ldsp + RING_OFF, g, S, E); }
        if (BOTH(2)) GRID_BAR();
    }
    for (int rep_ = 0; rep_ < 1 + ((MK_DUP >> 3) & 1); ++rep_)
    if (IN(3)) {
        PHASE_IDS();
        if (rep_ == 0 || ((MK_DUP >> 16) & 1) == 0) for (int p = vcu; p < 256; p += G) { const int bh = p >> 2, s = p & 3;
            att::prompt_unit(bh >> 3, bh & 7, 7 - s, Q, KN, KPE, V, OMLA, (char*)lds + RING_OFF);
            att::prompt_unit(bh >> 3, bh & 7, s, Q, KN, KPE, V, OMLA, (char*)lds + RING_OFF); }
        if (rep_ == 0 || ((MK_DUP >> 17) & 1) == 0) for (int p = vcu; p < 256; p += G) att::decode_unit(p >> 4, p & 15, Q, WUKn, cache_kv, cache_kr, CKVN, KPE, Wkv_t, PART, ML, (att::lptr)(ldsp + RING_OFF));
        if (IN(3) && IN(5)) GRID_BAR();
    }
    for (int rep_ = 0; rep_ < 1 + ((MK_DUP >> 5) & 1); ++rep_)
    if (IN(5)) {
        PHASE_IDS();
        const att::lptr UH = (att::lptr)(ldsp + RING_OFF + att::M_UH); LAS float* WDW = (LAS float*)(ldsp + RING_OFF + att::M_WDW);
        __syncthreads();
        { f32x4 tw[8];
#pragma unroll
          for (int k = 0; k < 8; ++k) { const int i = tid + 512 * k; tw[k] = *(const f32x4*)(w_dw + 4 * (i < CW * CC / 4 ? i : 0)); }
#pragma unroll
          for (int k = 0; k < 8; ++k) { const int i = tid + 512 * k; if (i < CW * CC / 4) *(LAS f32x4*)(WDW + 4 * i) = tw[k]; } }
        float bdw[8], gcn[8], bcn[8];
#pragma unroll
        for (int e = 0; e < 8; ++e) { bdw[e] = b_dw[8 * lane + e]; gcn[e] = g_cn[8 * lane + e]; bcn[e] = b_cn[8 * lane + e]; }
        const bool prun = (rep_ == 0) && ((MK_DUP >> 5) & 1);
        const bool p_nofill = prun && ((MK_DUP >> 22) & 1), p_nocomp = prun && ((MK_DUP >> 23) & 1);
        for (int it = (prun && ((MK_DUP >> 19) & 1)) ? vcu + 512 : vcu; it < ((prun && ((MK_DUP >> 18) & 1)) ? 512 : 512 + SBATCH); it += G) {
            __syncthreads();
            if (it < 512) { const int r0 = it * 32, b = r0 >> 11, s0 = r0 & (SEQ - 1);
                v4u tmp[8];
                if (!p_nofill) {
#pragma unroll
                for (int k = 0; k < 8; ++k) { const int i = tid + 512 * k, lr = (i >> 6) < 61 ? (i >> 6) : 61, ch = i & 63, s = s0 - CST + lr;
                    const v4u v = *(const v4u*)(U + ((size_t)b * SEQ + (s >= 0 ? s : 0)) * CC + ch * 8); tmp[k] = (s >= 0) ? v : (v4u){0u, 0u, 0u, 0u}; } }
#pragma unroll
                for (int k = 0; k < 8; ++k) { const int i = tid + 512 * k; if (i < 62 * 64 && !p_nofill) *(LAS v4u*)(UH + (i >> 6) * 1024 + (i & 63) * 16) = tmp[k]; }
                __syncthreads();
                if (!p_nocomp) att::mix_rows<4, false>(UH, WDW, wave * 4, (size_t)r0 + wave * 4, bdw, gcn, bcn, OMLA, MIX, lane);
            } else { const int bs = it - 512;
                f32x4 ta[4], tc[4]; v4u tu[2];
#pragma unroll
                for (int k = 0; k < 4; ++k) { const int i = tid + 512 * k, lr = (i >> 6) < CST - 1 ? (i >> 6) : CST - 1, ch = i & 63; const float* sp = st_conv + ((size_t)bs * CST + lr) * CC + ch * 8;
                    ta[k] = *(const f32x4*)sp; tc[k] = *(const f32x4*)(sp + 4); }
#pragma unroll
                for (int k = 0; k < 2; ++k) { const int i = tid + 512 * k; tu[k] = *(const v4u*)(U + ((size_t)TP + bs * SSEQ + (i >> 6)) * CC + (i & 63) * 8); }
#pragma unroll
                for (int k = 0; k < 4; ++k) { const int i = tid + 512 * k; v4u v; v.x = pk2(ta[k].x, ta[k].y); v.y = pk2(ta[k].z, ta[k].w); v.z = pk2(tc[k].x, tc[k].y); v.w = pk2(tc[k].z, tc[k].w);
                    if (i < CST * 64) *(LAS v4u*)(UH + (i >> 6) * 1024 + (i & 63) * 16) = v; }
#pragma unroll
                for (int k = 0; k < 2; ++k) { const int i = tid + 512 * k; *(LAS v4u*)(UH + (CST + (i >> 6)) * 1024 + (i & 63) * 16) = tu[k]; }
                __syncthreads();
                if (prun && ((MK_DUP >> 21) & 1)) att::mix_rows<2, false>(UH, WDW, wave * 2, (size_t)TP + bs * SSEQ + wave * 2, bdw, gcn, bcn, OMLA, MIX, lane);
                else att::mix_rows<2, true>(UH, WDW, wave * 2, (size_t)TP + bs * SSEQ + wave * 2, bdw, gcn, bcn, OMLA, MIX, lane, PART, ML);
            }
        }
        if (BOTH(5)) GRID_BAR();
    }
    if (IN(6)) {
        pg8::Gemm g{MIX, Wo_t, T, DM, DM}; pg8::PanelSplitOrder S; S.init(G, (int)blockIdx.x, DM, MT6);
        if ((MK_DUP >> 6) & 1) { pg8::PanelSplitOrder Sd; Sd.init(G, (int)blockIdx.x, DM, MT6, ((MK_DUP >> 15) & 1) == 0); pg8::EpiWo Ed{x_p, HB, (float*)(ws + WS_ML), (float*)(ws + WS_SLAB6), MT6, (MK_DUP >> 12) & 7};
            pg8::gemm_phase<pg8::EpiWo, pg8::PanelSplitOrder, true, true>(ldsp + RING_OFF, g, Sd, Ed); GRID_BAR(); }
        pg8::EpiWo E{x_p, HB, SSQ_H, (float*)(ws + WS_SLAB6), MT6, 0};
        pg8::gemm_phase<pg8::EpiWo, pg8::PanelSplitOrder, true, true>(ldsp + RING_OFF, g, S, E);
        if (BOTH(6)) GRID_BAR();
    }
    if (IN(7)) {
        PHASE_IDS();
        for (int r = gw; r < TS; r += NGW) { const GAS f32x4* xr = (const GAS f32x4*)(x_s + (size_t)r * DM) + lane; f32x4 v[4]; float s = 0.f;
#pragma unroll
            for (int j = 0; j < 4; ++j) v[j] = xr[64 * j];
            for (int sl = 0; sl < DM / 64 / MT6; ++sl) { const GAS f32x4* sr = (const GAS f32x4*)((const float*)(ws + WS_SLAB6) + ((size_t)sl * 256 + r) * DM) + lane;
#pragma unroll
                for (int j = 0; j < 4; ++j) v[j] += sr[64 * j]; }
            GAS unsigned long long* o8 = (GAS unsigned long long*)(HB + ((size_t)TP + r) * DM) + lane;
#pragma unroll
            for (int j = 0; j < 4; ++j) { s += (v[j].x * v[j].x + v[j].y * v[j].y) + (v[j].z * v[j].z + v[j].w * v[j].w); o8[64 * j] = (unsigned long long)pk2(v[j].x, v[j].y) | ((unsigned long long)pk2(v[j].z, v[j].w) << 32); }
            s = att::wave_sum(s); if (lane == 0) SSQ_H[TP + r] = s; }
        if (BOTH(7)) GRID_BAR();
    }
    if (IN(8)) {
        pg8::Gemm g{HB, Wgu_t, T, NGU, DM}; pg8::StaticOrder S; S.init(T, NGU, G, (int)blockIdx.x);
        if ((MK_DUP >> 8) & 1) { pg8::EpiGU Ed{ACT, SSQ_H, (MK_DUP >> 12) & 7};
            pg8::gemm_phase<pg8::EpiGU, pg8::StaticOrder, true, true>(ldsp + RING_OFF, g, S, Ed); GRID_BAR(); }
        pg8::EpiGU E{ACT, SSQ_H, 0};
        pg8::gemm_phase<pg8::EpiGU, pg8::StaticOrder, true, true>(ldsp + RING_OFF, g, S, E);
        if (BOTH(8)) GRID_BAR();
    }
    if (IN(9)) {
        pg8::Gemm g{ACT, Wd_t, T, DM, DFF}; pg8::PanelSplitOrder S; S.init(G, (int)blockIdx.x, DFF, MT8);
        if ((MK_DUP >> 9) & 1) { pg8::PanelSplitOrder Sd; Sd.init(G, (int)blockIdx.x, DFF, MT8, ((MK_DUP >> 15) & 1) == 0); pg8::EpiDown Ed{(bf16*)(ws + WS_H2), HB, (float*)(ws + WS_SLAB8), MT8};
            pg8::gemm_phase<pg8::EpiDown, pg8::PanelSplitOrder, true, true>(ldsp + RING_OFF, g, Sd, Ed); GRID_BAR(); }
        pg8::EpiDown E{(bf16*)(ws + WS_H2), HB, (float*)(ws + WS_SLAB8), MT8};
        pg8::gemm_phase<pg8::EpiDown, pg8::PanelSplitOrder, true, true>(ldsp + RING_OFF, g, S, E);
        if (BOTH(9)) GRID_BAR();
    }
    if (IN(10)) {
        PHASE_IDS();
        bf16* H2 = (bf16*)(ws + WS_H2);
        if ((MK_DUP >> 10) & 1) { for (int m = gw; m < T; m += NGW) rms_row(nullptr, g_final, nullptr, (float*)(ws + WS_XN) + (size_t)m * DM, lane, m >= TP ? (const float*)(ws + WS_SLAB8) + (size_t)(m - TP) * DM : nullptr, DFF / 64 / MT8, m >= TP ? HB + (size_t)m * DM : H2 + (size_t)m * DM); GRID_BAR(); }
        for (int m = gw; m < T; m += NGW) rms_row(nullptr, g_final, nullptr, Y + (size_t)m * DM, lane, m >= TP ? (const float*)(ws + WS_SLAB8) + (size_t)(m - TP) * DM : nullptr, DFF / 64 / MT8, m >= TP ? HB + (size_t)m * DM : H2 + (size_t)m * DM);
    }
#undef IN
#undef BOTH
}

extern "C" void kernel_launch(void* const* d_in, const int* in_sizes, int n_in, void* d_out, int out_size, void* d_ws, size_t ws_size, hipStream_t stream) {
    static int grid = 0;
    if (grid == 0) {
        if (n_in != 24 || in_sizes[0] != TP * DM || (size_t)out_size != O_END || ws_size < WS_END) { fprintf(stderr, "kernel_launch: shape mismatch (n_in %d, in0 %d, out %d, ws %zu); nothing launched\n", n_in, n_in > 0 ? in_sizes[0] : -1, out_size, ws_size); grid = -1; return; }
        int dev = 0, cus = 0, per_cu = 0;
        if (hipGetDevice(&dev) != hipSuccess || hipDeviceGetAttribute(&cus, hipDeviceAttributeMultiprocessorCount, dev) != hipSuccess) { fprintf(stderr, "kernel_launch: device query failed\n"); grid = -1; return; }
        if (hipFuncSetAttribute((const void*)mk_fwd, hipFuncAttributeMaxDynamicSharedMemorySize, LDS_BYTES) != hipSuccess) { fprintf(stderr, "kernel_launch: hipFuncSetAttribute failed\n"); grid = -1; return; }
        if (hipOccupancyMaxActiveBlocksPerMultiprocessor(&per_cu, (const void*)mk_fwd, NWAVES * 64, LDS_BYTES) != hipSuccess || per_cu < 1) { fprintf(stderr, "kernel_launch: occupancy query says %d workgroups per CU; nothing launched\n", per_cu); (void)hipGetLastError(); grid = -1; return; }
        grid = cus;
    }
    if (grid < 0) return;
    if (hipMemsetAsync((char*)d_ws + WS_CTL, 0, CTL_ZERO_BYTES, stream) != hipSuccess) { fprintf(stderr, "kernel_launch: hipMemsetAsync failed\n"); return; }
    Args a{};
    for (int i = 0; i < 24; ++i) a.in[i] = (const float*)d_in[i];
    a.out = (float*)d_out; a.ws = (unsigned char*)d_ws;
    for (int li = 0; li < N_LAUNCHES; ++li) {
        a.ph_lo = (N_LAUNCHES == NPHASE) ? li : 0; a.ph_hi = (N_LAUNCHES == NPHASE) ? li + 1 : NPHASE;
        hipLaunchKernelGGL(mk_fwd, dim3(grid), dim3(NWAVES * 64), LDS_BYTES, stream, a);
        const hipError_t le = hipPeekAtLastError();
        if (le != hipSuccess) { fprintf(stderr, "kernel_launch: launch %d failed: %s\n", li, hipGetErrorName(le)); break; }
    }
}
```

Measured before the change: 709.0 us.

## Preload residual accumulators before grid barriers, double-buffer decode KV, and batch RMSNorm rows

Several independent changes land together. The residual-init accumulators for the output and down projections are now loaded before the preceding grid barrier, so that latency hides behind barrier wait. The decode attention now double-buffers its LDS key tiles and keeps the q fragments in registers, which removes one __syncthreads per tile. Prompt RMSNorm rows are processed two per wave for more loads in flight, the conv decode tail is split into two half-items, the weight transpose loads are batched into registers, and the GU epilogue switches to buffer stores. The cost is higher register pressure from the extra preloaded accumulator arrays and more code complexity.

```diff
diff --git a/kernel.hip b/kernel.hip
--- a/kernel.hip
+++ b/kernel.hip
@@ -241,6 +241,7 @@
                     for (int m = 0; m < 4; ++m) asm volatile("" :: "v"(acc[ai][bj][m][0]), "v"(acc[ai][bj][m][1]));
             return; }
         const int c0 = u.pn * HALF + wc * 32 + 8 * fq;
+        const __amdgpu_buffer_rsrc_t rsrc = __builtin_amdgcn_make_buffer_rsrc(ACT, 0, 0x7fffffff, 0x00020000);
         float rr[2][4];
 #pragma unroll
         for (int ai = 0; ai < 2; ++ai)
@@ -253,7 +254,8 @@
                 const float r = rsqrtf(rr[ai][m] * (1.0f / DM) + EPS);
                 const f32x4 g0 = acc[ai][0][m][0] * r, g1 = acc[ai][0][m][1] * r, u0 = acc[ai][1][m][0] * r, u1 = acc[ai][1][m][1] * r;
                 const u32x4 w = pack8(g0 * sigm4(g0) * u0, g1 * sigm4(g1) * u1);
-                if (probe != 3) *(u32x4*)(ACT + row * DFF + c0) = w; else asm volatile("" :: "v"(w)); }
+                if (probe != 3) __builtin_amdgcn_raw_buffer_store_b128(w, rsrc, (unsigned)((row * DFF + c0) * 2), 0, 16);
+                else asm volatile("" :: "v"(w)); }
     }
 };
 
@@ -303,7 +305,7 @@
 };
 
 template <class Epi, class Sched, bool ALIGN_EPI = false, bool SP2 = false>
-__device__ __forceinline__ void gemm_phase(PG8_LAS unsigned char* lds, const Gemm g, const Sched& S, const Epi& E) {
+__device__ __forceinline__ void gemm_phase(PG8_LAS unsigned char* lds, const Gemm g, const Sched& S, const Epi& E, const f32x4 (&pre)[2][2][4][2], const bool use_pre) {
     int tid_ = threadIdx.x; asm volatile("" : "+v"(tid_));
     const int tid = tid_, wid = __builtin_amdgcn_readfirstlane(tid >> 6), lane = tid & 63, wr = wid >> 2, wc = wid & 3, fr = lane & 15, fq = lane >> 4;
     int K_ = g.K; asm volatile("" : "+s"(K_));
@@ -334,7 +336,16 @@
     f32x4 acc[2][2][4][2];
 #define PG8_ACC_INIT(u) do { if constexpr (Epi::HAS_INIT) { int t3 = tid; asm volatile("" : "+v"(t3)); E.init(acc, (u), wr, wc, t3 & 15, (t3 >> 4) & 3); } else { \
         _Pragma("unroll") for (int a = 0; a < 2; ++a) _Pragma("unroll") for (int b = 0; b < 2; ++b) _Pragma("unroll") for (int m = 0; m < 4; ++m) _Pragma("unroll") for (int n = 0; n < 2; ++n) acc[a][b][m][n] = (f32x4){0.f, 0.f, 0.f, 0.f}; } } while (0)
-    PG8_ACC_INIT(cur);
+    if (use_pre) {
+#pragma unroll
+        for (int a = 0; a < 2; ++a)
+#pragma unroll
+            for (int b2 = 0; b2 < 2; ++b2)
+#pragma unroll
+                for (int m = 0; m < 4; ++m)
+#pragma unroll
+                    for (int n = 0; n < 2; ++n) acc[a][b2][m][n] = pre[a][b2][m][n];
+    } else PG8_ACC_INIT(cur);
     bf16x8 At[4][2], B0[2][2], B1[2][2];
 #define PG8_UA(u) ((const char*)g.A + (size_t)(u).pm * tstep + (size_t)(u).kt0 * kstep)
 #define PG8_UB(u) ((const char*)g.Bt + (size_t)(u).pn * tstep + (size_t)(u).kt0 * kstep)
@@ -560,23 +571,23 @@
 #undef DMA_KV
 }
 
-constexpr int DQS = 592, D_QL = 0, D_KT = 128 * DQS, D_END = D_KT + 64 * DQS;
+constexpr int DQS = 592, D_KT = 0, D_QST = 0, D_END = 2 * 64 * DQS;
 __device__ __forceinline__ void decode_unit(int b, int sp, const bf16* Q, const bf16* __restrict__ WUKn, const float* __restrict__ cache_kv, const float* __restrict__ cache_kr,
                                             const bf16* __restrict__ CKVN, const bf16* __restrict__ KPE, const bf16* __restrict__ Wkv_t, float* PART, float* ML, lptr shm) {
     int tid_ = threadIdx.x; asm volatile("" : "+v"(tid_)); const int tid = tid_, lane = tid & 63, fr = lane & 15, g = lane >> 4; const int w = __builtin_amdgcn_readfirstlane(tid >> 6);
-    const lptr QLp = shm + D_QL, KTp = shm + D_KT;
+    const lptr KT0 = shm + D_KT, QST = shm + D_QST + w * 16 * DQS;
     const float* kc = cache_kv + ((size_t)b * PAST + (size_t)sp * 256) * KVL; const float* kr = cache_kr + ((size_t)b * PAST + (size_t)sp * 256) * RD;
     f32x4 pre[9];
 #define DEC_LOAD(t) do { const float* kc_ = kc + (size_t)(t) * 64 * KVL + tid * 4; _Pragma("unroll") for (int i_ = 0; i_ < 8; ++i_) pre[i_] = *(const f32x4*)(kc_ + i_ * 2048); \
         pre[8] = *(const f32x4*)(kr + (size_t)(t) * 64 * RD + tid * 4); } while (0)
-#define DEC_STORE() do { _Pragma("unroll") for (int i_ = 0; i_ < 8; ++i_) { u32x2 w_; w_.x = cvtpk_s(pre[i_][0], pre[i_][1]); w_.y = cvtpk_s(pre[i_][2], pre[i_][3]); \
-            *(LAS u32x2*)(KTp + ((tid >> 6) + 8 * i_) * DQS + (tid & 63) * 8) = w_; } \
+#define DEC_STORE(KTp) do { _Pragma("unroll") for (int i_ = 0; i_ < 8; ++i_) { u32x2 w_; w_.x = cvtpk_s(pre[i_][0], pre[i_][1]); w_.y = cvtpk_s(pre[i_][2], pre[i_][3]); \
+            *(LAS u32x2*)((KTp) + ((tid >> 6) + 8 * i_) * DQS + (tid & 63) * 8) = w_; } \
         { const int a_ = tid & 7; u32x2 w_; w_.x = cvtpk_s(pre[8][0], pre[8][1]); w_.y = cvtpk_s(pre[8][2], pre[8][3]); \
-            *(LAS u32x2*)(KTp + (tid >> 3) * DQS + 512 + 16 * (a_ & 3) + 8 * (a_ >> 2)) = w_; } } while (0)
+            *(LAS u32x2*)((KTp) + (tid >> 3) * DQS + 512 + 16 * (a_ & 3) + 8 * (a_ >> 2)) = w_; } } while (0)
     DEC_LOAD(0);
     __syncthreads();
     const bf16* qrow = Q + ((size_t)TP + b * SSEQ + fr) * NQ + w * 96;
-    *(LAS u32x4*)(QLp + (16 * w + fr) * DQS + 512 + 16 * g) = *(const u32x4*)(qrow + 64 + 8 * g);
+    *(LAS u32x4*)(QST + fr * DQS + 512 + 16 * g) = *(const u32x4*)(qrow + 64 + 8 * g);
     { const bf16x8 qf0 = *(const bf16x8*)(qrow + 8 * g), qf1 = *(const bf16x8*)(qrow + 32 + 8 * g);
 #pragma unroll 4
         for (int cb = 0; cb < 16; ++cb) { const bf16* wr_ = WUKn + (size_t)(16 * cb + fr) * 512 + w * 64 + 8 * g;
@@ -584,23 +595,28 @@
             a = __builtin_amdgcn_mfma_f32_16x16x32_bf16(*(const bf16x8*)wr_, qf0, a, 0, 0, 0);
             a = __builtin_amdgcn_mfma_f32_16x16x32_bf16(*(const bf16x8*)(wr_ + 32), qf1, a, 0, 0, 0);
             u32x2 w_; w_.x = cvtpk_s(a[0], a[1]); w_.y = cvtpk_s(a[2], a[3]);
-            *(LAS u32x2*)(QLp + (16 * w + fr) * DQS + (16 * cb + 4 * g) * 2) = w_; } }
-    DEC_STORE();
+            *(LAS u32x2*)(QST + fr * DQS + (16 * cb + 4 * g) * 2) = w_; } }
+    bf16x8 qf[9];
+#pragma unroll
+    for (int ds = 0; ds < 9; ++ds) qf[ds] = *(const LAS bf16x8*)(QST + fr * DQS + (32 * ds + 8 * g) * 2);
+    __syncthreads();
+    DEC_STORE(KT0);
+    DEC_LOAD(1);
     __syncthreads();
     const int NT = 4 + (sp == 15 ? 1 : 0);
     float m = -1e30f, l = 0.f; f32x4 o[16];
 #pragma unroll
     for (int cb = 0; cb < 16; ++cb) o[cb] = (f32x4){0.f, 0.f, 0.f, 0.f};
     for (int t = 0; t < NT; ++t) {
-        if (t + 1 < 4) DEC_LOAD(t + 1);
+        const lptr KTp = KT0 + (t & 1) * 64 * DQS, KTn = KT0 + ((t + 1) & 1) * 64 * DQS;
         f32x4 s[4];
 #pragma unroll
         for (int kb = 0; kb < 4; ++kb) s[kb] = (f32x4){0.f, 0.f, 0.f, 0.f};
 #pragma unroll
-        for (int ds = 0; ds < 9; ++ds) { const bf16x8 qf = *(const LAS bf16x8*)(QLp + (16 * w + fr) * DQS + (32 * ds + 8 * g) * 2);
+        for (int ds = 0; ds < 9; ++ds)
 #pragma unroll
             for (int kb = 0; kb < 4; ++kb) { const bf16x8 kf = *(const LAS bf16x8*)(KTp + (16 * kb + fr) * DQS + (32 * ds + 8 * g) * 2);
-                s[kb] = __builtin_amdgcn_mfma_f32_16x16x32_bf16(kf, qf, s[kb], 0, 0, 0); } }
+                s[kb] = __builtin_amdgcn_mfma_f32_16x16x32_bf16(kf, qf[ds], s[kb], 0, 0, 0); }
         if (t == 4) { s[1] = (f32x4){-1e30f, -1e30f, -1e30f, -1e30f}; s[2] = s[1]; s[3] = s[1]; }
         float rm = __builtin_fmaxf(__builtin_fmaxf(s[0][0], s[0][1]), __builtin_fmaxf(s[0][2], s[0][3]));
 #pragma unroll
@@ -626,14 +642,13 @@
                 const s16x4 hh = __builtin_bit_cast(s16x4, __builtin_amdgcn_ds_read_tr16_b64_v4i16((LAS v4i16_t*)(va + 16 * DQS)));
                 const bf16x8 vf = {lo[0], lo[1], lo[2], lo[3], hh[0], hh[1], hh[2], hh[3]};
                 o[cb] = __builtin_amdgcn_mfma_f32_16x16x32_bf16(vf, __builtin_bit_cast(bf16x8, pw[s2]), o[cb], 0, 0, 0); }
-        __syncthreads();
         if (t + 1 < NT) {
-            if (t + 1 < 4) { DEC_STORE(); }
+            if (t + 1 < 4) { DEC_STORE(KTn); if (t + 2 < 4) DEC_LOAD(t + 2); }
             else {
                 for (int idx = tid; idx < 16 * 36; idx += 512) { const int key = idx / 36, ch = idx - key * 36; const size_t row = (size_t)TP + b * SSEQ + key;
                     const u32x4 v = (ch < 32) ? *(const u32x4*)(CKVN + row * KVL + ch * 8) : *(const u32x4*)(KPE + row * RD + (ch - 32) * 8);
-                    *(LAS u32x4*)(KTp + key * DQS + ch * 16) = v; }
-                for (int idx = tid; idx < 48 * 37; idx += 512) { const int key = 16 + idx / 37, ch = idx % 37; *(LAS u32x4*)(KTp + key * DQS + ch * 16) = (u32x4){0u, 0u, 0u, 0u}; }
+                    *(LAS u32x4*)(KTn + key * DQS + ch * 16) = v; }
+                for (int idx = tid; idx < 48 * 37; idx += 512) { const int key = 16 + idx / 37, ch = idx % 37; *(LAS u32x4*)(KTn + key * DQS + ch * 16) = (u32x4){0u, 0u, 0u, 0u}; }
             }
         }
         __syncthreads();
@@ -839,8 +854,11 @@
 
 template <class Src> __device__ __forceinline__ void p0_transpose_item(const Src& S, int K, bf16* WT, LAS float* scr, int item, int lane) {
     const int nblk = Src::N / 32, kb = item / nblk, nb = item % nblk, k0 = 64 * kb, n0 = 32 * nb;
-#pragma unroll 8
-    for (int i = 0; i < 32; ++i) { const int kk = 2 * i + (lane >> 5); scr[kk * 33 + (lane & 31)] = S.load(k0 + kk, n0 + (lane & 31)); }
+    float tv[32];
+#pragma unroll
+    for (int i = 0; i < 32; ++i) tv[i] = S.load(k0 + 2 * i + (lane >> 5), n0 + (lane & 31));
+#pragma unroll
+    for (int i = 0; i < 32; ++i) scr[(2 * i + (lane >> 5)) * 33 + (lane & 31)] = tv[i];
     LDS_WAIT(); asm volatile("" ::: "memory");
     const int c = lane & 7;
 #pragma unroll
@@ -893,6 +911,27 @@
         else ((GAS f32x4*)out_f32 + lane)[64 * j] = o; }
 }
 
+template <bool IN_BF16, bool OUT_BF16> __device__ __forceinline__ void rms_rows2(const void* ina, const void* inb, const float* g, void* outa, void* outb, int lane) {
+    f32x4 v[2][4];
+#pragma unroll
+    for (int rr = 0; rr < 2; ++rr) { const void* in = rr ? inb : ina;
+#pragma unroll
+        for (int j = 0; j < 4; ++j) {
+            if (IN_BF16) { const unsigned long long h = ((const GAS unsigned long long*)in + lane)[64 * j]; const unsigned lo = (unsigned)h, hi = (unsigned)(h >> 32);
+                v[rr][j] = (f32x4){__uint_as_float(lo << 16), __uint_as_float(lo & 0xffff0000u), __uint_as_float(hi << 16), __uint_as_float(hi & 0xffff0000u)}; }
+            else v[rr][j] = ((const GAS f32x4*)in + lane)[64 * j]; } }
+    const GAS f32x4* gr = (const GAS f32x4*)g + lane;
+#pragma unroll
+    for (int rr = 0; rr < 2; ++rr) { float s = 0.f;
+#pragma unroll
+        for (int j = 0; j < 4; ++j) s += (v[rr][j].x * v[rr][j].x + v[rr][j].y * v[rr][j].y) + (v[rr][j].z * v[rr][j].z + v[rr][j].w * v[rr][j].w);
+        const float r = rsqrtf(att::wave_sum(s) * (1.0f / DM) + EPS); void* out = rr ? outb : outa;
+#pragma unroll
+        for (int j = 0; j < 4; ++j) { const f32x4 o = v[rr][j] * r * gr[64 * j];
+            if (OUT_BF16) ((GAS unsigned long long*)out + lane)[64 * j] = (unsigned long long)pk2(o.x, o.y) | ((unsigned long long)pk2(o.z, o.w) << 32);
+            else ((GAS f32x4*)out + lane)[64 * j] = o; } }
+}
+
 struct Args { const float* in[24]; float* out; unsigned char* ws; int ph_lo, ph_hi; };
 __global__ void __launch_bounds__(NWAVES * 64, 2) mk_fwd(Args args) {
     extern __shared__ __attribute__((aligned(16))) unsigned char lds[];
@@ -921,6 +960,8 @@
 #define IN(k) (lo <= (k) && (k) < hi)
 #define BOTH(k) (IN(k) && IN((k) + 1))
     const int gw = vcu * NWAVES + wave, NGW = G * NWAVES, NGT = G * NWAVES * 64;
+    f32x4 preacc[2][2][4][2], preacc9[2][2][4][2];
+#define PRELOAD(Sx, Ex, PA) do { pg8::Unit u_; if ((Sx).next(0, u_)) { int t_ = tid0; asm volatile("" : "+v"(t_)); (Ex).init(PA, u_, wave >> 2, wave & 3, t_ & 15, (t_ >> 4) & 3); } } while (0)
 
     for (int rep_ = 0; rep_ < 1 + ((MK_DUP >> 0) & 1); ++rep_)
     if (IN(0)) {
@@ -937,7 +978,8 @@
             if (r < I_GU) { const bool up = (((r % (NGU / 32)) * 32) & 255) >= 128; p0_transpose_item(SrcWgu{up ? w_up : w_gate, ln_ffn}, DM, Wgu_t, scr, r, lane); continue; } r -= I_GU;
             p0_transpose_item(SrcWd{w_down}, DFF, Wd_t, scr, r, lane);
         }
-        for (int m = gw; m < T; m += NGW) rms_row(m < TP ? x_p + (size_t)m * DM : x_s + (size_t)(m - TP) * DM, ln_mix, XN + (size_t)m * DM, nullptr, lane);
+        for (int m = gw; m < TP; m += 2 * NGW) { const int m2 = (m + NGW < TP) ? m + NGW : m; rms_rows2<false, true>(x_p + (size_t)m * DM, x_p + (size_t)m2 * DM, ln_mix, XN + (size_t)m * DM, XN + (size_t)m2 * DM, lane); }
+        for (int m = TP + gw; m < T; m += NGW) rms_row(x_s + (size_t)(m - TP) * DM, ln_mix, XN + (size_t)m * DM, nullptr, lane);
         for (int i = gtid; i < NPOS * 16; i += NGT) { const int pi = i >> 4, fi = i & 15; const int pos = pi < SEQ ? pi : PAST + (pi - SEQ);
             const double ang = (double)pos * exp2(-(double)fi * 0.8304820237218406);
             ROPE[2 * i] = (float)cos(ang); ROPE[2 * i + 1] = (float)sin(ang); }
@@ -950,19 +992,19 @@
     if (IN(1)) {
         pg8::Gemm g{XN, W1t, T, N1, DM}; pg8::StaticOrder S; S.init(T, N1, G, (int)blockIdx.x);
         if ((MK_DUP >> 1) & 1) { pg8::EpiProj Ed{CKVN, CQ, KPE, U, out, (float*)(ws + WS_ML), g_kv, ROPE, (LAS float*)(ldsp + EX_OFF)};
-            pg8::gemm_phase<pg8::EpiProj, pg8::StaticOrder, true, true>(ldsp + RING_OFF, g, S, Ed); GRID_BAR(); }
+            pg8::gemm_phase<pg8::EpiProj, pg8::StaticOrder, true, true>(ldsp + RING_OFF, g, S, Ed, preacc, false); GRID_BAR(); }
         pg8::EpiProj E{CKVN, CQ, KPE, U, out, SSQ_Q, g_kv, ROPE, (LAS float*)(ldsp + EX_OFF)};
-        pg8::gemm_phase<pg8::EpiProj, pg8::StaticOrder, true, true>(ldsp + RING_OFF, g, S, E);
+        pg8::gemm_phase<pg8::EpiProj, pg8::StaticOrder, true, true>(ldsp + RING_OFF, g, S, E, preacc, false);
         if (BOTH(1)) GRID_BAR();
     }
     for (int rep_ = 0; rep_ < 1 + ((MK_DUP >> 2) & 1); ++rep_)
     if (IN(2)) {
         { pg8::Gemm g{CQ, Wq_t, T, NQ, QL}; pg8::StaticOrder S; S.init(T, NQ, G, (int)blockIdx.x);
           pg8::EpiQ E{Q, SSQ_Q, ROPE};
-          pg8::gemm_phase<pg8::EpiQ, pg8::StaticOrder, true, true>(ldsp + RING_OFF, g, S, E); }
+          pg8::gemm_phase<pg8::EpiQ, pg8::StaticOrder, true, true>(ldsp + RING_OFF, g, S, E, preacc, false); }
         { pg8::Gemm g{CKVN, Wkv_t, TP, NKV, KVL}; pg8::StaticOrder S; S.init(TP, NKV, G, (int)blockIdx.x);
           pg8::EpiBf16 E{KN, 512, 512, (size_t)(WS_V - WS_KN) / 2};
-          pg8::gemm_phase<pg8::EpiBf16, pg8::StaticOrder, true, true>(ldsp + RING_OFF, g, S, E); }
+          pg8::gemm_phase<pg8::EpiBf16, pg8::StaticOrder, true, true>(ldsp + RING_OFF, g, S, E, preacc, false); }
         if (BOTH(2)) GRID_BAR();
     }
     for (int rep_ = 0; rep_ < 1 + ((MK_DUP >> 3) & 1); ++rep_)
@@ -989,7 +1031,7 @@
         for (int e = 0; e < 8; ++e) { bdw[e] = b_dw[8 * lane + e]; gcn[e] = g_cn[8 * lane + e]; bcn[e] = b_cn[8 * lane + e]; }
         const bool prun = (rep_ == 0) && ((MK_DUP >> 5) & 1);
         const bool p_nofill = prun && ((MK_DUP >> 22) & 1), p_nocomp = prun && ((MK_DUP >> 23) & 1);
-        for (int it = (prun && ((MK_DUP >> 19) & 1)) ? vcu + 512 : vcu; it < ((prun && ((MK_DUP >> 18) & 1)) ? 512 : 512 + SBATCH); it += G) {
+        for (int it = (prun && ((MK_DUP >> 19) & 1)) ? vcu + 512 : vcu; it < ((prun && ((MK_DUP >> 18) & 1)) ? 512 : 512 + 2 * SBATCH); it += G) {
             __syncthreads();
             if (it < 512) { const int r0 = it * 32, b = r0 >> 11, s0 = r0 & (SEQ - 1);
                 v4u tmp[8];
@@ -1001,31 +1043,28 @@
                 for (int k = 0; k < 8; ++k) { const int i = tid + 512 * k; if (i < 62 * 64 && !p_nofill) *(LAS v4u*)(UH + (i >> 6) * 1024 + (i & 63) * 16) = tmp[k]; }
                 __syncthreads();
                 if (!p_nocomp) att::mix_rows<4, false>(UH, WDW, wave * 4, (size_t)r0 + wave * 4, bdw, gcn, bcn, OMLA, MIX, lane);
-            } else { const int bs = it - 512;
-                f32x4 ta[4], tc[4]; v4u tu[2];
-#pragma unroll
-                for (int k = 0; k < 4; ++k) { const int i = tid + 512 * k, lr = (i >> 6) < CST - 1 ? (i >> 6) : CST - 1, ch = i & 63; const float* sp = st_conv + ((size_t)bs * CST + lr) * CC + ch * 8;
-                    ta[k] = *(const f32x4*)sp; tc[k] = *(const f32x4*)(sp + 4); }
-#pragma unroll
-                for (int k = 0; k < 2; ++k) { const int i = tid + 512 * k; tu[k] = *(const v4u*)(U + ((size_t)TP + bs * SSEQ + (i >> 6)) * CC + (i & 63) * 8); }
-#pragma unroll
-                for (int k = 0; k < 4; ++k) { const int i = tid + 512 * k; v4u v; v.x = pk2(ta[k].x, ta[k].y); v.y = pk2(ta[k].z, ta[k].w); v.z = pk2(tc[k].x, tc[k].y); v.w = pk2(tc[k].z, tc[k].w);
-                    if (i < CST * 64) *(LAS v4u*)(UH + (i >> 6) * 1024 + (i & 63) * 16) = v; }
-#pragma unroll
-                for (int k = 0; k < 2; ++k) { const int i = tid + 512 * k; *(LAS v4u*)(UH + (CST + (i >> 6)) * 1024 + (i & 63) * 16) = tu[k]; }
+            } else { const int bs = (it - 512) >> 1, half = (it - 512) & 1;
+                v4u tmp[5];
+#pragma unroll
+                for (int k = 0; k < 5; ++k) { const int i = tid + 512 * k, lr = (i >> 6) < 37 ? (i >> 6) : 37, ch = i & 63, ci = 8 * half + lr;
+                    const float* sp = st_conv + ((size_t)bs * CST + (ci < CST ? ci : CST - 1)) * CC + ch * 8; const f32x4 a = *(const f32x4*)sp, c = *(const f32x4*)(sp + 4);
+                    const v4u uu = *(const v4u*)(U + ((size_t)TP + bs * SSEQ + (ci >= CST ? ci - CST : 0)) * CC + ch * 8);
+                    v4u v; v.x = pk2(a.x, a.y); v.y = pk2(a.z, a.w); v.z = pk2(c.x, c.y); v.w = pk2(c.z, c.w);
+                    tmp[k] = (ci < CST) ? v : uu; }
+#pragma unroll
+                for (int k = 0; k < 5; ++k) { const int i = tid + 512 * k; if (i < 38 * 64) *(LAS v4u*)(UH + (i >> 6) * 1024 + (i & 63) * 16) = tmp[k]; }
                 __syncthreads();
-                if (prun && ((MK_DUP >> 21) & 1)) att::mix_rows<2, false>(UH, WDW, wave * 2, (size_t)TP + bs * SSEQ + wave * 2, bdw, gcn, bcn, OMLA, MIX, lane);
-                else att::mix_rows<2, true>(UH, WDW, wave * 2, (size_t)TP + bs * SSEQ + wave * 2, bdw, gcn, bcn, OMLA, MIX, lane, PART, ML);
+                att::mix_rows<1, true>(UH, WDW, wave, (size_t)TP + bs * SSEQ + 8 * half + wave, bdw, gcn, bcn, OMLA, MIX, lane, PART, ML);
             }
         }
-        if (BOTH(5)) GRID_BAR();
+        if (BOTH(5)) { pg8::PanelSplitOrder S6; S6.init(G, (int)blockIdx.x, DM, MT6); pg8::EpiWo E6{x_p, HB, SSQ_H, (float*)(ws + WS_SLAB6), MT6, 0}; PRELOAD(S6, E6, preacc); GRID_BAR(); }
     }
     if (IN(6)) {
         pg8::Gemm g{MIX, Wo_t, T, DM, DM}; pg8::PanelSplitOrder S; S.init(G, (int)blockIdx.x, DM, MT6);
         if ((MK_DUP >> 6) & 1) { pg8::PanelSplitOrder Sd; Sd.init(G, (int)blockIdx.x, DM, MT6, ((MK_DUP >> 15) & 1) == 0); pg8::EpiWo Ed{x_p, HB, (float*)(ws + WS_ML), (float*)(ws + WS_SLAB6), MT6, (MK_DUP >> 12) & 7};
-            pg8::gemm_phase<pg8::EpiWo, pg8::PanelSplitOrder, true, true>(ldsp + RING_OFF, g, Sd, Ed); GRID_BAR(); }
+            pg8::gemm_phase<pg8::EpiWo, pg8::PanelSplitOrder, true, true>(ldsp + RING_OFF, g, Sd, Ed, preacc, false); GRID_BAR(); }
         pg8::EpiWo E{x_p, HB, SSQ_H, (float*)(ws + WS_SLAB6), MT6, 0};
-        pg8::gemm_phase<pg8::EpiWo, pg8::PanelSplitOrder, true, true>(ldsp + RING_OFF, g, S, E);
+        pg8::gemm_phase<pg8::EpiWo, pg8::PanelSplitOrder, true, true>(ldsp + RING_OFF, g, S, E, preacc, IN(5) && MK_DUP == 0);
         if (BOTH(6)) GRID_BAR();
     }
     if (IN(7)) {
@@ -1045,24 +1084,25 @@
     if (IN(8)) {
         pg8::Gemm g{HB, Wgu_t, T, NGU, DM}; pg8::StaticOrder S; S.init(T, NGU, G, (int)blockIdx.x);
         if ((MK_DUP >> 8) & 1) { pg8::EpiGU Ed{ACT, SSQ_H, (MK_DUP >> 12) & 7};
-            pg8::gemm_phase<pg8::EpiGU, pg8::StaticOrder, true, true>(ldsp + RING_OFF, g, S, Ed); GRID_BAR(); }
+            pg8::gemm_phase<pg8::EpiGU, pg8::StaticOrder, true, true>(ldsp + RING_OFF, g, S, Ed, preacc, false); GRID_BAR(); }
         pg8::EpiGU E{ACT, SSQ_H, 0};
-        pg8::gemm_phase<pg8::EpiGU, pg8::StaticOrder, true, true>(ldsp + RING_OFF, g, S, E);
-        if (BOTH(8)) GRID_BAR();
+        pg8::gemm_phase<pg8::EpiGU, pg8::StaticOrder, true, true>(ldsp + RING_OFF, g, S, E, preacc, false);
+        if (BOTH(8)) { pg8::PanelSplitOrder S9; S9.init(G, (int)blockIdx.x, DFF, MT8); pg8::EpiDown E9{(bf16*)(ws + WS_H2), HB, (float*)(ws + WS_SLAB8), MT8}; PRELOAD(S9, E9, preacc9); GRID_BAR(); }
     }
     if (IN(9)) {
         pg8::Gemm g{ACT, Wd_t, T, DM, DFF}; pg8::PanelSplitOrder S; S.init(G, (int)blockIdx.x, DFF, MT8);
         if ((MK_DUP >> 9) & 1) { pg8::PanelSplitOrder Sd; Sd.init(G, (int)blockIdx.x, DFF, MT8, ((MK_DUP >> 15) & 1) == 0); pg8::EpiDown Ed{(bf16*)(ws + WS_H2), HB, (float*)(ws + WS_SLAB8), MT8};
-            pg8::gemm_phase<pg8::EpiDown, pg8::PanelSplitOrder, true, true>(ldsp + RING_OFF, g, Sd, Ed); GRID_BAR(); }
+            pg8::gemm_phase<pg8::EpiDown, pg8::PanelSplitOrder, true, true>(ldsp + RING_OFF, g, Sd, Ed, preacc, false); GRID_BAR(); }
         pg8::EpiDown E{(bf16*)(ws + WS_H2), HB, (float*)(ws + WS_SLAB8), MT8};
-        pg8::gemm_phase<pg8::EpiDown, pg8::PanelSplitOrder, true, true>(ldsp + RING_OFF, g, S, E);
+        pg8::gemm_phase<pg8::EpiDown, pg8::PanelSplitOrder, true, true>(ldsp + RING_OFF, g, S, E, preacc9, IN(8) && MK_DUP == 0);
         if (BOTH(9)) GRID_BAR();
     }
     if (IN(10)) {
         PHASE_IDS();
         bf16* H2 = (bf16*)(ws + WS_H2);
         if ((MK_DUP >> 10) & 1) { for (int m = gw; m < T; m += NGW) rms_row(nullptr, g_final, nullptr, (float*)(ws + WS_XN) + (size_t)m * DM, lane, m >= TP ? (const float*)(ws + WS_SLAB8) + (size_t)(m - TP) * DM : nullptr, DFF / 64 / MT8, m >= TP ? HB + (size_t)m * DM : H2 + (size_t)m * DM); GRID_BAR(); }
-        for (int m = gw; m < T; m += NGW) rms_row(nullptr, g_final, nullptr, Y + (size_t)m * DM, lane, m >= TP ? (const float*)(ws + WS_SLAB8) + (size_t)(m - TP) * DM : nullptr, DFF / 64 / MT8, m >= TP ? HB + (size_t)m * DM : H2 + (size_t)m * DM);
+        for (int m = gw; m < TP; m += 2 * NGW) { const int m2 = (m + NGW < TP) ? m + NGW : m; rms_rows2<true, false>(H2 + (size_t)m * DM, H2 + (size_t)m2 * DM, g_final, Y + (size_t)m * DM, Y + (size_t)m2 * DM, lane); }
+        for (int m = TP + gw; m < T; m += NGW) rms_row(nullptr, g_final, nullptr, Y + (size_t)m * DM, lane, (const float*)(ws + WS_SLAB8) + (size_t)(m - TP) * DM, DFF / 64 / MT8, HB + (size_t)m * DM);
     }
 #undef IN
 #undef BOTH
```

Measured after the change: 687.4 us. 1.03x faster.
